# Performance work log

Hardware: AMD Instinct MI355X
Metric: run time of the kernel (lower is better)

The kernel has to match this reference:

```python
"""Hybrid streaming encoder trunk, one inference step: DEPTH layers run for two request groups that share every parameter array.

Layer (post-norm stream x, already LayerNorm-ed):
  proj = x @ w_in + b_in, whose columns are partitioned into
    [q_a | k_a | v_a | g_a | q_b | k_b | v_b | g_b | q_idx | k_idx | w_idx | r_a | r_b]
  branch A: stick-breaking attention (H_A heads, strictly causal per frame, no positional term) * silu(g_a)
  branch B: DSA sparse attention (indexer top-k over chunk-admissible keys, gathered multi-query softmax
            attention with the shared T5 relative-position bias) * silu(g_b)
  merged = sigmoid(r_a) * (y_a @ w_proj_a) + sigmoid(r_b) * (y_b @ w_proj_b)
  x <- LayerNorm(ALPHA * x + merged @ w_out)            (DeepNorm post-norm)

Inputs:
  x_prompt (BATCH, SEQ, D_MODEL), x_sample (DEC_BATCH, DEC_SEQ, D_MODEL)
  cache_sb_k, cache_sb_v   (DEPTH, DEC_BATCH, PAST_LEN, H_A, HD_A)
  cache_dsa_k, cache_dsa_v (DEPTH, DEC_BATCH, PAST_LEN, HD_B)
  cache_idx_k              (DEPTH, DEC_BATCH, PAST_LEN, D_IDX)
  weights: ln_in_g, ln_in_b (D_MODEL,); w_in (DEPTH, D_MODEL, D_IN); b_in (DEPTH, D_IN);
           w_proj_a (DEPTH, W_A, D_MODEL); w_proj_b (DEPTH, W_B, D_MODEL); w_out (DEPTH, D_MODEL, D_MODEL);
           ln_g, ln_b (DEPTH, D_MODEL); rel_bias (N_BUCKETS, H_B) shared by all layers.
Returns the tuple
  (y_prompt (BATCH, SEQ, D_MODEL), y_sample (DEC_BATCH, DEC_SEQ, D_MODEL),
   new_sb_k_p, new_sb_v_p (DEPTH, BATCH, SEQ, H_A, HD_A), new_dsa_k_p, new_dsa_v_p (DEPTH, BATCH, SEQ, HD_B),
   new_idx_k_p (DEPTH, BATCH, SEQ, D_IDX),
   new_sb_k_s, new_sb_v_s (DEPTH, DEC_BATCH, DEC_SEQ, H_A, HD_A), new_dsa_k_s, new_dsa_v_s (DEPTH, DEC_BATCH, DEC_SEQ, HD_B),
   new_idx_k_s (DEPTH, DEC_BATCH, DEC_SEQ, D_IDX))
"""
import math
import jax, jax.numpy as jnp
from jax import lax
import numpy as np

D_MODEL = 1024
BATCH = 32
SEQ = 2048
DEPTH = 4
DEC_BATCH = 8
DEC_SEQ = 64
PAST_LEN = 1024

CHUNK = 64
Q_BLOCK = 128
H_A = 8
HD_A = 64
W_A = H_A * HD_A
H_B = 8
HD_B = 64
W_B = H_B * HD_B
H_IDX = 8
D_IDX = 64
MAX_SELECT = 256
N_BUCKETS = 32
MAX_DISTANCE = 128
LN_EPS = 1e-5
ALPHA = (2 * DEPTH) ** 0.25
BETA = (8 * DEPTH) ** -0.25
SB_SCALE = HD_A ** -0.5
ATT_SCALE = HD_B ** -0.5
SPLIT_SIZES = (W_A, W_A, W_A, W_A, W_B, HD_B, HD_B, W_B, H_IDX * D_IDX, D_IDX, H_IDX, D_MODEL, D_MODEL)
D_IN = 4 * W_A + 2 * W_B + 2 * HD_B + H_IDX * D_IDX + D_IDX + H_IDX + 2 * D_MODEL


def layer_norm(x, g, b):
    xf = x.astype(jnp.float32)
    mu = jnp.mean(xf, axis=-1, keepdims=True)
    var = jnp.mean(jnp.square(xf - mu), axis=-1, keepdims=True)
    return ((xf - mu) * lax.rsqrt(var + LN_EPS) * g + b).astype(x.dtype)


def t5_bucket(rel):
    '''Bidirectional T5 bucket of rel = key_pos - query_pos (int32).'''
    half = N_BUCKETS // 2
    max_exact = half // 2
    n = jnp.abs(rel)
    n_f = jnp.maximum(n, 1).astype(jnp.float32)
    large = max_exact + (jnp.log(n_f / max_exact) / math.log(MAX_DISTANCE / max_exact)
                         * (half - max_exact)).astype(jnp.int32)
    large = jnp.minimum(large, half - 1)
    return jnp.where(rel > 0, half, 0) + jnp.where(n < max_exact, n, large)


def stick_breaking(q, k, v, q_pos, k_pos):
    '''q (B,T,H,d), k/v (B,L,H,d) -> (B,T,H,d).
    A[t,s] = sigmoid(z_ts) * prod_{s<j<t} (1 - sigmoid(z_tj)), s < t, in log space.'''
    z = jnp.einsum('bthd,bshd->bhts', q, k).astype(jnp.float32) * SB_SCALE
    before = k_pos[None, :] < q_pos[:, None]
    log_keep = jnp.where(before, jax.nn.log_sigmoid(-z), 0.0)
    later = lax.cumsum(log_keep, axis=3, reverse=True) - log_keep
    a = jnp.where(before, jnp.exp(jax.nn.log_sigmoid(z) + later), 0.0)
    return jnp.einsum('bhts,bshd->bthd', a.astype(v.dtype), v)


def sparse_attention(q, k, v, q_idx, w_idx, k_idx, q_pos, k_pos, rel_bias, n_select):
    '''DSA: q (B,T,H_B,HD_B), k/v (B,L,HD_B), q_idx (B,T,H_IDX,D_IDX), w_idx (B,T,H_IDX), k_idx (B,L,D_IDX).'''
    admissible = (k_pos[None, :] // CHUNK) <= (q_pos[:, None] // CHUNK)
    head_scores = jax.nn.relu(jnp.einsum('bthi,bsi->bths', q_idx, k_idx).astype(jnp.float32))
    index_score = jnp.einsum('bth,bths->bts', w_idx.astype(jnp.float32), head_scores)
    index_score = jnp.where(admissible[None], index_score, -jnp.inf)
    _, sel = lax.top_k(index_score, n_select)
    sel_pos = k_pos[sel]
    valid = (sel_pos // CHUNK) <= (q_pos[None, :, None] // CHUNK)
    gather = jax.vmap(lambda rows, idx: rows[idx])
    k_sel = gather(k, sel)
    v_sel = gather(v, sel)
    logits = jnp.einsum('bthd,btkd->bhtk', q, k_sel).astype(jnp.float32) * ATT_SCALE
    bias = rel_bias[t5_bucket(sel_pos - q_pos[None, :, None])]
    logits = logits + jnp.moveaxis(bias, 3, 1).astype(jnp.float32)
    logits = jnp.where(valid[:, None], logits, -jnp.inf)
    p = jax.nn.softmax(logits, axis=-1)
    return jnp.einsum('bhtk,btkd->bthd', p.astype(v.dtype), v_sel)


def _to_blocks(a):
    b, t = a.shape[:2]
    return jnp.moveaxis(a.reshape(b, t // Q_BLOCK, Q_BLOCK, *a.shape[2:]), 1, 0)


def _from_blocks(a):
    a = jnp.moveaxis(a, 0, 1)
    return a.reshape(a.shape[0], a.shape[1] * a.shape[2], *a.shape[3:])


def _blockwise(fn, q_arrays, q_pos):
    '''Apply fn to 128-query blocks (keys stay whole).'''
    xs = tuple(_to_blocks(a) for a in q_arrays) + (q_pos.reshape(-1, Q_BLOCK),)
    return _from_blocks(lax.map(lambda args: fn(*args), xs))


def _split_points():
    return [int(c) for c in np.cumsum(SPLIT_SIZES)[:-1]]


def trunk_layer(x, past, q_pos, k_pos, blocked, n_select, w_in, b_in, w_pa, w_pb, w_out, ln_g, ln_b, rel_bias):
    b, t, _ = x.shape
    proj = x @ w_in + b_in
    (q_a, k_a, v_a, g_a, q_b, k_b, v_b, g_b, q_i, k_i, w_i, r_a, r_b) = jnp.split(proj, _split_points(), axis=-1)
    q_a = q_a.reshape(b, t, H_A, HD_A)
    k_a = k_a.reshape(b, t, H_A, HD_A)
    v_a = v_a.reshape(b, t, H_A, HD_A)
    q_b = q_b.reshape(b, t, H_B, HD_B)
    q_i = q_i.reshape(b, t, H_IDX, D_IDX)
    new_rows = (k_a, v_a, k_b, v_b, k_i)
    if past is not None:
        k_a, v_a, k_b, v_b, k_i = (jnp.concatenate([p, n], axis=1) for p, n in zip(past, new_rows))
    if blocked:
        y_a = _blockwise(lambda qa, qp: stick_breaking(qa, k_a, v_a, qp, k_pos), (q_a,), q_pos)
        y_b = _blockwise(lambda qb, qi, wi, qp: sparse_attention(qb, k_b, v_b, qi, wi, k_i, qp, k_pos, rel_bias, n_select),
                         (q_b, q_i, w_i), q_pos)
    else:
        y_a = stick_breaking(q_a, k_a, v_a, q_pos, k_pos)
        y_b = sparse_attention(q_b, k_b, v_b, q_i, w_i, k_i, q_pos, k_pos, rel_bias, n_select)
    y_a = y_a.reshape(b, t, W_A) * jax.nn.silu(g_a)
    y_b = y_b.reshape(b, t, W_B) * jax.nn.silu(g_b)
    merged = jax.nn.sigmoid(r_a) * (y_a @ w_pa) + jax.nn.sigmoid(r_b) * (y_b @ w_pb)
    x = layer_norm(ALPHA * x + merged @ w_out, ln_g, ln_b)
    return x, new_rows


def setup_inputs(seed: int = 0) -> dict:
    key = jax.random.key(seed)
    ks = jax.random.split(key, 18)
    nrm = jax.random.normal
    f32 = jnp.float32
    col_scale = jnp.concatenate([jnp.full((n,), s, f32) for n, s in zip(
        SPLIT_SIZES, (1.0, 1.0, BETA, 1.0, 1.0, 1.0, BETA, 1.0, 1.0, 1.0, 1.0, 1.0, 1.0))])
    return {
        'x_prompt': nrm(ks[0], (BATCH, SEQ, D_MODEL), f32),
        'x_sample': nrm(ks[1], (DEC_BATCH, DEC_SEQ, D_MODEL), f32),
        'cache_sb_k': nrm(ks[2], (DEPTH, DEC_BATCH, PAST_LEN, H_A, HD_A), f32),
        'cache_sb_v': BETA * nrm(ks[3], (DEPTH, DEC_BATCH, PAST_LEN, H_A, HD_A), f32),
        'cache_dsa_k': nrm(ks[4], (DEPTH, DEC_BATCH, PAST_LEN, HD_B), f32),
        'cache_dsa_v': BETA * nrm(ks[5], (DEPTH, DEC_BATCH, PAST_LEN, HD_B), f32),
        'cache_idx_k': nrm(ks[6], (DEPTH, DEC_BATCH, PAST_LEN, D_IDX), f32),
        'ln_in_g': 1.0 + 0.02 * nrm(ks[7], (D_MODEL,), f32),
        'ln_in_b': 0.02 * nrm(ks[8], (D_MODEL,), f32),
        'w_in': nrm(ks[9], (DEPTH, D_MODEL, D_IN), f32) * (D_MODEL ** -0.5) * col_scale,
        'b_in': 0.02 * nrm(ks[10], (DEPTH, D_IN), f32),
        'w_proj_a': nrm(ks[11], (DEPTH, W_A, D_MODEL), f32) * (W_A ** -0.5),
        'w_proj_b': nrm(ks[12], (DEPTH, W_B, D_MODEL), f32) * (W_B ** -0.5),
        'w_out': nrm(ks[13], (DEPTH, D_MODEL, D_MODEL), f32) * (D_MODEL ** -0.5) * BETA,
        'ln_g': 1.0 + 0.02 * nrm(ks[14], (DEPTH, D_MODEL), f32),
        'ln_b': 0.02 * nrm(ks[15], (DEPTH, D_MODEL), f32),
        'rel_bias': 0.2 * nrm(ks[16], (N_BUCKETS, H_B), f32),
    }


def reference(x_prompt, x_sample, cache_sb_k, cache_sb_v, cache_dsa_k, cache_dsa_v, cache_idx_k,
              ln_in_g, ln_in_b, w_in, b_in, w_proj_a, w_proj_b, w_out, ln_g, ln_b, rel_bias):
    seq = x_prompt.shape[1]
    dec_seq = x_sample.shape[1]
    past_len = cache_sb_k.shape[2]
    pos_prompt = jnp.arange(seq, dtype=jnp.int32)
    pos_keys_s = jnp.arange(past_len + dec_seq, dtype=jnp.int32)
    pos_query_s = pos_keys_s[past_len:]
    n_sel_prompt = min(MAX_SELECT, seq // 4)
    n_sel_sample = min(MAX_SELECT, (past_len + dec_seq) // 4)
    hp = layer_norm(x_prompt, ln_in_g, ln_in_b)
    hs = layer_norm(x_sample, ln_in_g, ln_in_b)
    rows_p, rows_s = [], []
    for layer in range(DEPTH):
        weights = (w_in[layer], b_in[layer], w_proj_a[layer], w_proj_b[layer], w_out[layer],
                   ln_g[layer], ln_b[layer], rel_bias)
        hp, new_p = trunk_layer(hp, None, pos_prompt, pos_prompt, True, n_sel_prompt, *weights)
        past = (cache_sb_k[layer], cache_sb_v[layer], cache_dsa_k[layer], cache_dsa_v[layer], cache_idx_k[layer])
        hs, new_s = trunk_layer(hs, past, pos_query_s, pos_keys_s, False, n_sel_sample, *weights)
        rows_p.append(new_p)
        rows_s.append(new_s)
    new_sb_k_p, new_sb_v_p, new_dsa_k_p, new_dsa_v_p, new_idx_k_p = (jnp.stack(r) for r in zip(*rows_p))
    new_sb_k_s, new_sb_v_s, new_dsa_k_s, new_dsa_v_s, new_idx_k_s = (jnp.stack(r) for r in zip(*rows_s))
    return (hp, hs, new_sb_k_p, new_sb_v_p, new_dsa_k_p, new_dsa_v_p, new_idx_k_p,
            new_sb_k_s, new_sb_v_s, new_dsa_k_s, new_dsa_v_s, new_idx_k_s)
```

## Files before the change

kernel.hip:

```cpp
#include <hip/hip_runtime.h>
#include <hip/hip_cooperative_groups.h>
#include <cstdio>
#include <type_traits>
namespace cg = cooperative_groups;

#ifndef USE_COOP
#define USE_COOP 1
#endif

#define DI __device__ __forceinline__
typedef unsigned short bf16_t;
using bf16x8 = __attribute__((ext_vector_type(8))) short;
using bf16x4 = __attribute__((ext_vector_type(4))) short;
using f32x4  = __attribute__((ext_vector_type(4))) float;

constexpr int D_MODEL = 1024, BATCH = 32, SEQ = 2048, DEPTH = 4, DEC_BATCH = 8, DEC_SEQ = 64, PAST = 1024, LS = 1088;
constexpr int MP = BATCH * SEQ;
constexpr int MS = DEC_BATCH * DEC_SEQ;
constexpr int MT = MP + MS;
constexpr int D_IN = 5832, D_INP = 5888;
constexpr float LN_EPS = 1e-5f;
constexpr float ALPHA = 1.681792830507429f;
constexpr float SB_SCALE = 0.125f, ATT_SCALE = 0.125f;
constexpr int NTHREADS = 512, NWAVES = 8;
constexpr int LDS_S = 0, LDS_BM = 131072, LDS_BTAB = 139264, LDS_RB = 143360, LDS_SLOT = 144384, LDS_KI = 144448, LDS_BYTES = 162880;

constexpr size_t O_Y = 0, O_KAP = 67633152, O_VAP = 201850880, O_KBP = 336068608, O_VBP = 352845824, O_KIP = 369623040,
                 O_KAS = 386400256, O_VAS = 387448832, O_KBS = 388497408, O_VBS = 388628480, O_KIS = 388759552;
constexpr int OUT_TOTAL = 388890624;

struct Params {
  const float* x_prompt; const float* x_sample;
  const float* c_sb_k; const float* c_sb_v; const float* c_dsa_k; const float* c_dsa_v; const float* c_idx_k;
  const float* ln_in_g; const float* ln_in_b; const float* w_in; const float* b_in; const float* w_pa; const float* w_pb;
  const float* w_out; const float* ln_g; const float* ln_b; const float* rel_bias;
  float* out;
  bf16_t* Xb; bf16_t* QA; bf16_t* GA; bf16_t* GB; bf16_t* QB; bf16_t* QI;
  bf16_t* KAp; bf16_t* VATp; bf16_t* KAs; bf16_t* VATs;
  bf16_t* KBp; bf16_t* VBTp; bf16_t* KIp; bf16_t* KBs; bf16_t* VBTs; bf16_t* KIs;
  float* WI; bf16_t* RA; bf16_t* RB;
  bf16_t* WinT; bf16_t* WpaT; bf16_t* WpbT; bf16_t* WoutT;
  unsigned char* btab; int* ctr;
};

DI unsigned short f2bf(float x) { unsigned u = __float_as_uint(x); u += 0x7fffu + ((u >> 16) & 1u); return (unsigned short)(u >> 16); }
DI float bf2f(short h) { return __uint_as_float(((unsigned)(unsigned short)h) << 16); }
typedef __bf16 hbf16x2 __attribute__((ext_vector_type(2)));
typedef float f32x2v __attribute__((ext_vector_type(2)));
typedef unsigned u32x2v __attribute__((ext_vector_type(2)));
typedef unsigned u32x4v __attribute__((ext_vector_type(4)));
DI unsigned pk2(float lo, float hi) { f32x2v v; v.x = lo; v.y = hi; return __builtin_bit_cast(unsigned, __builtin_convertvector(v, hbf16x2)); }
DI bf16x4 pack4(float a, float b, float c, float d) { u32x2v u; u.x = pk2(a, b); u.y = pk2(c, d); return __builtin_bit_cast(bf16x4, u); }
DI bf16x8 pack8(const float (&e)[8]) { u32x4v u; u.x = pk2(e[0], e[1]); u.y = pk2(e[2], e[3]); u.z = pk2(e[4], e[5]); u.w = pk2(e[6], e[7]); return __builtin_bit_cast(bf16x8, u); }
DI bf16x8 ld8(const bf16_t* p) { return *reinterpret_cast<const bf16x8*>(p); }
DI bf16x4 ld4(const bf16_t* p) { return *reinterpret_cast<const bf16x4*>(p); }
DI void st4(bf16_t* p, bf16x4 v) { *reinterpret_cast<bf16x4*>(p) = v; }
DI f32x4 mfma16(bf16x8 a, bf16x8 b, f32x4 c) { return __builtin_amdgcn_mfma_f32_16x16x32_bf16(a, b, c, 0, 0, 0); }
DI int otid() { int t = threadIdx.x; asm volatile("" : "+v"(t)); return t; }
DI float sigmoidf_(float x) { return 1.f / (1.f + __expf(-x)); }
struct F2 { float lo, hi; };
DI F2 swap16(float x) { const unsigned u = __float_as_uint(x); auto r = __builtin_amdgcn_permlane16_swap(u, u, false, false); return F2{__uint_as_float(r[0]), __uint_as_float(r[1])}; }
DI F2 swap32(float x) { const unsigned u = __float_as_uint(x); auto r = __builtin_amdgcn_permlane32_swap(u, u, false, false); return F2{__uint_as_float(r[0]), __uint_as_float(r[1])}; }
DI float row_sum16(float x) {
  x += __uint_as_float(__builtin_amdgcn_update_dpp(0, __float_as_uint(x), 0xB1, 0xF, 0xF, true));
  x += __uint_as_float(__builtin_amdgcn_update_dpp(0, __float_as_uint(x), 0x4E, 0xF, 0xF, true));
  x += __uint_as_float(__builtin_amdgcn_update_dpp(0, __float_as_uint(x), 0x141, 0xF, 0xF, true));
  x += __uint_as_float(__builtin_amdgcn_update_dpp(0, __float_as_uint(x), 0x140, 0xF, 0xF, true));
  return x;
}
DI float wave_sum(float x) { x = row_sum16(x); F2 a = swap16(x); x = a.lo + a.hi; F2 b = swap32(x); return b.lo + b.hi; }
DI int hsum32(int x) {
  x += __builtin_amdgcn_update_dpp(0, x, 0xB1, 0xF, 0xF, true);
  x += __builtin_amdgcn_update_dpp(0, x, 0x4E, 0xF, 0xF, true);
  x += __builtin_amdgcn_update_dpp(0, x, 0x141, 0xF, 0xF, true);
  x += __builtin_amdgcn_update_dpp(0, x, 0x140, 0xF, 0xF, true);
  auto r = __builtin_amdgcn_permlane16_swap((unsigned)x, (unsigned)x, false, false);
  return (int)(r[0] + r[1]);
}
DI void gbar(unsigned* ctr, unsigned target) {
  asm volatile("s_waitcnt vmcnt(0)" ::: "memory");
  __syncthreads();
  if (threadIdx.x == 0) {
    __builtin_amdgcn_fence(__ATOMIC_RELEASE, "agent");
    asm volatile("s_waitcnt vmcnt(0)" ::: "memory");
    __hip_atomic_fetch_add(ctr, 1u, __ATOMIC_RELAXED, __HIP_MEMORY_SCOPE_AGENT);
    while (__hip_atomic_load(ctr, __ATOMIC_RELAXED, __HIP_MEMORY_SCOPE_AGENT) < target) __builtin_amdgcn_s_sleep(2);
    __builtin_amdgcn_fence(__ATOMIC_ACQUIRE, "agent");
    asm volatile("s_waitcnt vmcnt(0)" ::: "memory");
  }
  __syncthreads();
}

DI void ln_row_wave(const float* src, const float* g, const float* b, float* d32, bf16_t* db, int lane) {
  float4 v[4]; float s = 0.f;
#pragma unroll
  for (int i = 0; i < 4; ++i) { v[i] = reinterpret_cast<const float4*>(src)[lane + 64 * i]; s += v[i].x + v[i].y + v[i].z + v[i].w; }
  s = wave_sum(s);
  const float mu = s * (1.f / 1024.f);
  float q = 0.f;
#pragma unroll
  for (int i = 0; i < 4; ++i) { float a = v[i].x - mu, bb = v[i].y - mu, c = v[i].z - mu, d = v[i].w - mu; q += a * a + bb * bb + c * c + d * d; }
  q = wave_sum(q);
  const float rstd = rsqrtf(q * (1.f / 1024.f) + LN_EPS);
#pragma unroll
  for (int i = 0; i < 4; ++i) {
    float4 gg = reinterpret_cast<const float4*>(g)[lane + 64 * i], bb = reinterpret_cast<const float4*>(b)[lane + 64 * i];
    float4 o;
    o.x = (v[i].x - mu) * rstd * gg.x + bb.x; o.y = (v[i].y - mu) * rstd * gg.y + bb.y;
    o.z = (v[i].z - mu) * rstd * gg.z + bb.z; o.w = (v[i].w - mu) * rstd * gg.w + bb.w;
    reinterpret_cast<float4*>(d32)[lane + 64 * i] = o;
    st4(db + 4 * (lane + 64 * i), pack4(o.x, o.y, o.z, o.w));
  }
}

DI void tconv_tile(const float* src, int ldsrc, int K, bf16_t* dst, int n0, int k0, bool winmap, float* tile) {
  const int tid = otid();
#pragma unroll
  for (int rr = 0; rr < 8; ++rr) {
    const int kl = rr * 8 + (tid >> 6), nl = tid & 63, np = n0 + nl;
    int n = np; bool ok = true;
    if (winmap) { if (np >= 3840) n = np - 56; else if (np >= 3784) ok = false; }
    tile[kl * 65 + nl] = ok ? src[(size_t)(k0 + kl) * ldsrc + n] : 0.f;
  }
  __syncthreads();
#pragma unroll
  for (int rr = 0; rr < 8; ++rr) {
    const int nl = rr * 8 + (tid >> 6), kl = tid & 63;
    dst[(size_t)(n0 + nl) * K + k0 + kl] = f2bf(tile[kl * 65 + nl]);
  }
  __syncthreads();
}

DI void convert_layer(const Params& p, int l, char* smem) {
  float* tile = reinterpret_cast<float*>(smem);
  const int G = gridDim.x;
  for (int it = blockIdx.x; it < 1984; it += G) {
    if (it < 1472) { int nt = it >> 4, kt = it & 15; tconv_tile(p.w_in + (size_t)l * 1024 * D_IN, D_IN, 1024, p.WinT, nt * 64, kt * 64, true, tile); }
    else if (it < 1600) { int i = it - 1472; int nt = i >> 3, kt = i & 7; tconv_tile(p.w_pa + (size_t)l * 512 * 1024, 1024, 512, p.WpaT, nt * 64, kt * 64, false, tile); }
    else if (it < 1728) { int i = it - 1600; int nt = i >> 3, kt = i & 7; tconv_tile(p.w_pb + (size_t)l * 512 * 1024, 1024, 512, p.WpbT, nt * 64, kt * 64, false, tile); }
    else { int i = it - 1728; int nt = i >> 4, kt = i & 15; tconv_tile(p.w_out + (size_t)l * 1024 * 1024, 1024, 1024, p.WoutT, nt * 64, kt * 64, false, tile); }
  }
  const int gtid = blockIdx.x * NTHREADS + otid(), gn = G * NTHREADS;
#pragma unroll 4
  for (int idx = gtid; idx < 8 * 1024 * 512; idx += gn) {
    int b = idx >> 19, rem = idx & ((1 << 19) - 1);
    p.KAs[(size_t)b * LS * 512 + rem] = f2bf(p.c_sb_k[(size_t)l * 8 * 1024 * 512 + idx]);
  }
#pragma unroll 4
  for (int idx = gtid; idx < 8 * 512 * 1024; idx += gn) {
    int b = idx >> 19, hd = (idx >> 10) & 511, t = idx & 1023;
    p.VATs[((size_t)b * 512 + hd) * LS + t] = f2bf(p.c_sb_v[(((size_t)l * 8 + b) * 1024 + t) * 512 + hd]);
  }
  for (int idx = gtid; idx < 8 * 1024 * 64; idx += gn) {
    int b = idx >> 16, rem = idx & 65535;
    p.KBs[(size_t)b * LS * 64 + rem] = f2bf(p.c_dsa_k[(size_t)l * 8 * 65536 + idx]);
    p.KIs[(size_t)b * LS * 64 + rem] = f2bf(p.c_idx_k[(size_t)l * 8 * 65536 + idx]);
    int d = (idx >> 10) & 63, t = idx & 1023;
    p.VBTs[((size_t)b * 64 + d) * LS + t] = f2bf(p.c_dsa_v[(((size_t)l * 8 + b) * 1024 + t) * 64 + d]);
  }
}

DI void phase_prologue(const Params& p, char* smem) {
  const int tid = otid(), lane = tid & 63;
  if (blockIdx.x == 0 && tid < 16) p.ctr[tid] = 0;
  for (int i = blockIdx.x * NTHREADS + tid; i < 4096; i += gridDim.x * NTHREADS) {
    int rel = i - 2047; int n = rel < 0 ? -rel : rel;
    float nf = (float)(n > 1 ? n : 1);
    int large = 8 + (int)(logf(nf / 8.f) / 2.7725887f * 8.f);
    large = large < 15 ? large : 15;
    int bk = (rel > 0 ? 16 : 0) + (n < 8 ? n : large);
    p.btab[i] = (unsigned char)bk;
  }
  for (int row = blockIdx.x * NWAVES + (tid >> 6); row < MT; row += gridDim.x * NWAVES) {
    const float* src = row < MP ? p.x_prompt + (size_t)row * 1024 : p.x_sample + (size_t)(row - MP) * 1024;
    ln_row_wave(src, p.ln_in_g, p.ln_in_b, p.out + (size_t)row * 1024, p.Xb + (size_t)row * 1024, lane);
  }
  convert_layer(p, 0, smem);
}


namespace pg8 {
#define PG8_LAS __attribute__((address_space(3)))
constexpr int BM = 256, BK = 64, HALF = 128, HTB = HALF * BK * 2, STAGE_BYTES = 8 * HTB, NXCD = 8, WGM = 8;
DI int lds_byte(int r, int c) { const int st = (r >> 4) * 2 + (c >> 5), rr = r & 15, cc = c & 31, ob = rr * 64 + cc * 2; return st * 1024 + (ob ^ (((ob >> 9) & 1) << 5)); }
DI void stage_rc(int b, int& R, int& C) { const int st = b / 1024, sb = b % 1024, swz = sb ^ (((sb >> 9) & 1) << 5); R = (st >> 1) * 16 + swz / 64; C = (st & 1) * 32 + (swz % 64) / 2; }
DI int perm32(int rho) { const int n = rho >> 4, i = rho & 15; return 8 * (i >> 2) + 4 * n + (i & 3); }
struct Unit { int pm, pn; };
struct Gemm { const bf16_t* A; const bf16_t* Bt; int M, N, K; };
struct StaticOrder {
    int nM, nN, nwg, G, c;
    DI void init(int M, int N, int G_, int c_) { nM = M / BM; nN = N / BM; nwg = nM * nN; G = G_; c = c_; }
    DI bool next(int i, Unit& u) const {
        const long L = (long)i * G + c; if (L >= nwg) return false;
        int wgid = (int)L; { const int q = nwg / NXCD, r = nwg % NXCD, xcd = wgid % NXCD, off = wgid / NXCD; wgid = (xcd < r ? xcd * (q + 1) : r * (q + 1) + (xcd - r) * q) + off; }
        const int nig = WGM * nN, gid = wgid / nig, fm = gid * WGM, gsz = (nM - fm) < WGM ? (nM - fm) : WGM;
        u.pm = fm + ((wgid % nig) % gsz); u.pn = (wgid % nig) / gsz; return true;
    }
    DI void a_ready(const Unit&) const {}
    DI void done(const Unit&) const {}
};
template <class Epi, class Sched>
__device__ __forceinline__ void gemm_phase(PG8_LAS unsigned char* lds, const Gemm g, const Sched& S, const Epi& E) {
    const int tid = otid(), wid = __builtin_amdgcn_readfirstlane(tid >> 6), lane = tid & 63, wr = wid >> 2, wc = wid & 3, fr = lane & 15, fq = lane >> 4;
    const int K = g.K, nt = K / BK;
    unsigned voffA[2], voffB[2];
#pragma unroll
    for (int i = 0; i < 2; ++i) { int R, C; stage_rc(tid * 16 + i * 8192, R, C); const int Rb = Epi::PERM ? ((R & ~31) + perm32(R & 31)) : R;
        voffA[i] = (unsigned)(R * K + C) * 2u; voffB[i] = (unsigned)(Rb * K + C) * 2u; }
    const size_t kstep = (size_t)(BK * 2);
    const size_t hstep = (size_t)HALF * K * 2;
    const size_t tstep = 2 * hstep;
    const unsigned ldsw = (unsigned)wid * 1024u;
    const int aoff = lds_byte(wr * 64 + fr, fq * 8), boff = lds_byte(wc * 32 + fr, fq * 8);
#define PG8_SA(b, h) (((b) * 2 + (h)) * HTB)
#define PG8_SB(b, h) ((4 + (b) * 2 + (h)) * HTB)
#define PG8_STAGE(bufoff, gbase, voff) do { _Pragma("unroll") for (int _i = 0; _i < 2; ++_i) \
        __builtin_amdgcn_global_load_lds((const unsigned*)((const char*)(gbase) + (voff)[_i]), (PG8_LAS unsigned*)(lds + (bufoff) + ldsw + _i * 8192), 16, 0, 0); } while (0)
#define PG8_LDA(dst, b, h) do { _Pragma("unroll") for (int m = 0; m < 4; ++m) _Pragma("unroll") for (int k = 0; k < 2; ++k) dst[m][k] = *(const PG8_LAS bf16x8*)(lds + PG8_SA(b, h) + aoff + m * 2048 + k * 1024); } while (0)
#define PG8_LDB(dst, b, h) do { _Pragma("unroll") for (int n = 0; n < 2; ++n) _Pragma("unroll") for (int k = 0; k < 2; ++k) dst[n][k] = *(const PG8_LAS bf16x8*)(lds + PG8_SB(b, h) + boff + n * 2048 + k * 1024); } while (0)
#define PG8_MMA(ai, bj, At, Bt) do { __builtin_amdgcn_s_setprio(1); _Pragma("unroll") for (int m = 0; m < 4; ++m) _Pragma("unroll") for (int n = 0; n < 2; ++n) _Pragma("unroll") for (int k = 0; k < 2; ++k) \
        acc[ai][bj][m][n] = __builtin_amdgcn_mfma_f32_16x16x32_bf16(Bt[n][k], At[m][k], acc[ai][bj][m][n], 0, 0, 0); __builtin_amdgcn_s_setprio(0); } while (0)
#define PG8_WAIT_V(n) asm volatile("s_waitcnt vmcnt(" #n ")" ::: "memory")
#define PG8_WAIT_L(n) asm volatile("s_waitcnt lgkmcnt(" #n ")" ::: "memory")
#define PG8_BAR __builtin_amdgcn_s_barrier()
#define PG8_SCHED __builtin_amdgcn_sched_barrier(0)
    Unit cur, nxt; int ui = 0;
    if (!S.next(0, cur)) return;
    f32x4 acc[2][2][4][2];
#pragma unroll
    for (int a = 0; a < 2; ++a)
#pragma unroll
        for (int b = 0; b < 2; ++b)
#pragma unroll
            for (int m = 0; m < 4; ++m)
#pragma unroll
                for (int n = 0; n < 2; ++n) acc[a][b][m][n] = (f32x4){0.f, 0.f, 0.f, 0.f};
    bf16x8 At[4][2], B0[2][2], B1[2][2];
    const char* cA = (const char*)g.A + (size_t)cur.pm * tstep; const char* cB = (const char*)g.Bt + (size_t)cur.pn * tstep;
    S.a_ready(cur);
    PG8_STAGE(PG8_SB(0, 0), cB, voffB); PG8_STAGE(PG8_SA(0, 0), cA, voffA); PG8_STAGE(PG8_SB(0, 1), cB + hstep, voffB); PG8_STAGE(PG8_SA(0, 1), cA + hstep, voffA);
    if (wr == 1) PG8_BAR;
    PG8_WAIT_V(4); PG8_BAR;
    PG8_STAGE(PG8_SB(1, 0), cB + kstep, voffB); PG8_STAGE(PG8_SA(1, 0), cA + kstep, voffA); PG8_STAGE(PG8_SB(1, 1), cB + hstep + kstep, voffB);
    PG8_WAIT_V(6); PG8_BAR;
    for (;;) {
        const bool has_next = S.next(ui + 1, nxt);
        const char* nA = has_next ? (const char*)g.A + (size_t)nxt.pm * tstep : cA; const char* nB = has_next ? (const char*)g.Bt + (size_t)nxt.pn * tstep : cB;
        for (int t = 0; t < nt; t += 2) {
            const bool last = (t == nt - 2);
            const char* a1 = cA + (size_t)(t + 1) * kstep;
            const char* a2 = last ? nA : cA + (size_t)(t + 2) * kstep; const char* b2 = last ? nB : cB + (size_t)(t + 2) * kstep;
            const char* a3 = a2 + kstep; const char* b3 = b2 + kstep;
            if (last && has_next) S.a_ready(nxt);
            PG8_LDB(B0, 0, 0); PG8_SCHED; PG8_LDA(At, 0, 0); PG8_STAGE(PG8_SA(1, 1), a1 + hstep, voffA);
            PG8_WAIT_L(8); PG8_BAR; PG8_WAIT_L(0); PG8_MMA(0, 0, At, B0); PG8_BAR; PG8_SCHED;
            PG8_LDB(B1, 0, 1); PG8_STAGE(PG8_SB(0, 0), b2, voffB);
            PG8_BAR; PG8_WAIT_L(0); PG8_MMA(0, 1, At, B1); PG8_BAR;
            PG8_LDA(At, 0, 1); PG8_STAGE(PG8_SA(0, 0), a2, voffA);
            PG8_BAR; PG8_WAIT_L(0); PG8_MMA(1, 0, At, B0); PG8_BAR; PG8_SCHED;
            PG8_STAGE(PG8_SB(0, 1), b2 + hstep, voffB);
            PG8_WAIT_V(6); PG8_BAR; PG8_MMA(1, 1, At, B1); PG8_BAR;
            PG8_LDB(B0, 1, 0); PG8_SCHED; PG8_LDA(At, 1, 0); PG8_STAGE(PG8_SA(0, 1), a2 + hstep, voffA);
            PG8_WAIT_L(8); PG8_BAR; PG8_WAIT_L(0); PG8_MMA(0, 0, At, B0); PG8_BAR; PG8_SCHED;
            PG8_LDB(B1, 1, 1); PG8_STAGE(PG8_SB(1, 0), b3, voffB);
            PG8_BAR; PG8_WAIT_L(0); PG8_MMA(0, 1, At, B1); PG8_BAR;
            PG8_LDA(At, 1, 1); PG8_STAGE(PG8_SA(1, 0), a3, voffA);
            PG8_BAR; PG8_WAIT_L(0); PG8_MMA(1, 0, At, B0); PG8_BAR; PG8_SCHED;
            PG8_STAGE(PG8_SB(1, 1), b3 + hstep, voffB);
            PG8_WAIT_V(6); PG8_BAR; PG8_MMA(1, 1, At, B1); PG8_BAR;
        }
        if constexpr (!Epi::AFTER_DRAIN) { E(acc, cur, wr, wc, fr, fq); S.done(cur); }
        if (!has_next) break;
#pragma unroll
        for (int a = 0; a < 2; ++a)
#pragma unroll
            for (int b = 0; b < 2; ++b)
#pragma unroll
                for (int m = 0; m < 4; ++m)
#pragma unroll
                    for (int n = 0; n < 2; ++n) acc[a][b][m][n] = (f32x4){0.f, 0.f, 0.f, 0.f};
        cur = nxt; cA = nA; cB = nB; ++ui;
    }
    PG8_WAIT_V(0);
    if (wr == 0) PG8_BAR;
    PG8_BAR;
    if constexpr (Epi::AFTER_DRAIN) { E.fused(acc, cur, wr, wc, fr, fq, lds, wid, lane); S.done(cur); }
#undef PG8_SA
#undef PG8_SB
#undef PG8_STAGE
#undef PG8_LDA
#undef PG8_LDB
#undef PG8_MMA
#undef PG8_WAIT_V
#undef PG8_WAIT_L
#undef PG8_BAR
#undef PG8_SCHED
}
}

DI bf16x4 pack4v(const f32x4 v) { return pack4(v[0], v[1], v[2], v[3]); }

constexpr size_t al256(size_t x) { return (x + 255) & ~(size_t)255; }
constexpr size_t OFF_XB = 0;
constexpr size_t OFF_QA = OFF_XB + al256((size_t)MT * 1024 * 2);
constexpr size_t OFF_GA = OFF_QA + al256((size_t)MT * 512 * 2);
constexpr size_t OFF_GB = OFF_GA + al256((size_t)MT * 512 * 2);
constexpr size_t OFF_QB = OFF_GB + al256((size_t)MT * 512 * 2);
constexpr size_t OFF_QI = OFF_QB + al256((size_t)MT * 512 * 2);
constexpr size_t OFF_KAP = OFF_QI + al256((size_t)MT * 512 * 2);
constexpr size_t OFF_VATP = OFF_KAP + al256((size_t)MP * 512 * 2);
constexpr size_t OFF_KAS = OFF_VATP + al256((size_t)MP * 512 * 2);
constexpr size_t OFF_VATS = OFF_KAS + al256((size_t)8 * LS * 512 * 2);
constexpr size_t OFF_KBP = OFF_VATS + al256((size_t)8 * LS * 512 * 2);
constexpr size_t OFF_VBTP = OFF_KBP + al256((size_t)MP * 64 * 2);
constexpr size_t OFF_KIP = OFF_VBTP + al256((size_t)MP * 64 * 2);
constexpr size_t OFF_KBS = OFF_KIP + al256((size_t)MP * 64 * 2);
constexpr size_t OFF_VBTS = OFF_KBS + al256((size_t)8 * LS * 64 * 2);
constexpr size_t OFF_KIS = OFF_VBTS + al256((size_t)8 * LS * 64 * 2);
constexpr size_t OFF_WI = OFF_KIS + al256((size_t)8 * LS * 64 * 2);
constexpr size_t OFF_RA = OFF_WI + al256((size_t)MT * 8 * 4);
constexpr size_t OFF_RB = OFF_RA + al256((size_t)MT * 1024 * 2);

struct EpiProj {
  static constexpr bool PERM = false, AFTER_DRAIN = false;
  const Params& p; int layer;
  template <int GRP>
  DI void run(const f32x4 (&acc)[2][2][4][2], const pg8::Unit& u, int wr, int wc, int fr, int fq) const {
    constexpr int T = GRP ? LS : SEQ;
    const float* bin = p.b_in + (size_t)layer * D_IN;
    char* ws = reinterpret_cast<char*>(p.Xb);
#pragma unroll
    for (int bj = 0; bj < 2; ++bj) {
      const int nt = 2 * u.pn + bj;
      f32x4 bias[2];
#pragma unroll
      for (int n = 0; n < 2; ++n) {
        const int np = nt * 128 + 32 * wc + 16 * n + 4 * fq;
        bias[n] = f32x4{0.f, 0.f, 0.f, 0.f};
        if (np < 3784) bias[n] = *reinterpret_cast<const f32x4*>(bin + np);
        else if (np >= 3840) bias[n] = *reinterpret_cast<const f32x4*>(bin + np - 56);
      }
      const bool simple = (nt < 4) || (nt >= 12 && nt < 20) || (nt >= 21 && nt < 29) || (nt >= 30);
      if (simple) {
        size_t off; int ld, c0, act;
        if (nt < 4) { off = OFF_QA; ld = 512; c0 = nt * 128; act = 0; }
        else if (nt < 16) { off = OFF_GA; ld = 512; c0 = (nt - 12) * 128; act = 1; }
        else if (nt < 20) { off = OFF_QB; ld = 512; c0 = (nt - 16) * 128; act = 0; }
        else if (nt < 25) { off = OFF_GB; ld = 512; c0 = (nt - 21) * 128; act = 1; }
        else if (nt < 29) { off = OFF_QI; ld = 512; c0 = (nt - 25) * 128; act = 0; }
        else if (nt < 38) { off = OFF_RA; ld = 1024; c0 = (nt - 30) * 128; act = 2; }
        else { off = OFF_RB; ld = 1024; c0 = (nt - 38) * 128; act = 2; }
        bf16_t* dst = reinterpret_cast<bf16_t*>(ws + off) + c0 + 32 * wc + 4 * fq;
#pragma unroll
        for (int ai = 0; ai < 2; ++ai)
#pragma unroll
          for (int m = 0; m < 4; ++m) {
            int row = u.pm * 256 + 128 * ai + 64 * wr + 16 * m + fr;
            asm volatile("" : "+v"(row));
            bf16_t* rp = dst + (size_t)row * ld;
#pragma unroll
            for (int n = 0; n < 2; ++n) {
              f32x4 v = acc[ai][bj][m][n] + bias[n];
              if (act != 0) {
#pragma unroll
                for (int j = 0; j < 4; ++j) { const float sg = sigmoidf_(v[j]); v[j] = (act == 1) ? v[j] * sg : sg; }
              }
              st4(rp + 16 * n, pack4v(v));
            }
          }
      } else {
#pragma unroll
        for (int ai = 0; ai < 2; ++ai)
#pragma unroll
          for (int m = 0; m < 4; ++m) {
            int row = u.pm * 256 + 128 * ai + 64 * wr + 16 * m + fr;
            asm volatile("" : "+v"(row));
            int bb, tt;
            if (!GRP) { bb = row >> 11; tt = row & 2047; } else { const int ms = row - MP; bb = ms >> 6; tt = PAST + (ms & 63); }
            const size_t orow = GRP ? (size_t)layer * MS + (row - MP) : (size_t)layer * MP + row;
#pragma unroll
            for (int n = 0; n < 2; ++n) {
              int ct = 32 * wc + 16 * n + 4 * fq;
              asm volatile("" : "+v"(ct));
              const f32x4 v = acc[ai][bj][m][n] + bias[n];
              if (nt < 8) {
                const int c = (nt - 4) * 128 + ct;
                *reinterpret_cast<f32x4*>(p.out + (GRP ? O_KAS : O_KAP) + orow * 512 + c) = v;
                bf16_t* kd = GRP ? p.KAs + ((size_t)bb * LS + tt) * 512 + c : p.KAp + (size_t)row * 512 + c;
                st4(kd, pack4v(v));
              } else if (nt < 12) {
                const int c = (nt - 8) * 128 + ct;
                *reinterpret_cast<f32x4*>(p.out + (GRP ? O_VAS : O_VAP) + orow * 512 + c) = v;
                bf16_t* vd = (GRP ? p.VATs : p.VATp) + ((size_t)bb * 512 + c) * T + tt;
                vd[0] = f2bf(v[0]); vd[T] = f2bf(v[1]); vd[2 * T] = f2bf(v[2]); vd[3 * T] = f2bf(v[3]);
              } else if (nt == 20) {
                if (wc < 2) {
                  *reinterpret_cast<f32x4*>(p.out + (GRP ? O_KBS : O_KBP) + orow * 64 + ct) = v;
                  st4((GRP ? p.KBs : p.KBp) + ((size_t)bb * T + tt) * 64 + ct, pack4v(v));
                } else {
                  const int c = ct - 64;
                  *reinterpret_cast<f32x4*>(p.out + (GRP ? O_VBS : O_VBP) + orow * 64 + c) = v;
                  bf16_t* vd = (GRP ? p.VBTs : p.VBTp) + ((size_t)bb * 64 + c) * T + tt;
                  vd[0] = f2bf(v[0]); vd[T] = f2bf(v[1]); vd[2 * T] = f2bf(v[2]); vd[3 * T] = f2bf(v[3]);
                }
              } else {
                if (wc < 2) {
                  *reinterpret_cast<f32x4*>(p.out + (GRP ? O_KIS : O_KIP) + orow * 64 + ct) = v;
                  st4((GRP ? p.KIs : p.KIp) + ((size_t)bb * T + tt) * 64 + ct, pack4v(v));
                } else if (ct < 72) {
                  *reinterpret_cast<f32x4*>(p.WI + (size_t)row * 8 + (ct - 64)) = v;
                }
              }
            }
          }
      }
    }
  }
  DI void operator()(const f32x4 (&acc)[2][2][4][2], const pg8::Unit& u, int wr, int wc, int fr, int fq) const {
    if (u.pm < MP / 256) run<0>(acc, u, wr, wc, fr, fq); else run<1>(acc, u, wr, wc, fr, fq);
  }
};

template <int MODE>
struct EpiTail {
  static constexpr bool PERM = false, AFTER_DRAIN = false;
  const Params& p;
  DI void operator()(const f32x4 (&acc)[2][2][4][2], const pg8::Unit& u, int wr, int wc, int fr, int fq) const {
    bf16_t* MERGED = p.GA;
#pragma unroll
    for (int ai = 0; ai < 2; ++ai)
#pragma unroll
      for (int m = 0; m < 4; ++m) {
        const int row = u.pm * 256 + 128 * ai + 64 * wr + 16 * m + fr;
#pragma unroll
        for (int bj = 0; bj < 2; ++bj)
#pragma unroll
          for (int n = 0; n < 2; ++n) {
            const size_t idx = (size_t)row * 1024 + u.pn * 256 + 128 * bj + 32 * wc + 16 * n + 4 * fq;
            const f32x4 a = acc[ai][bj][m][n];
            if (MODE == 0) {
              const bf16x4 g = ld4(p.RA + idx);
              st4(MERGED + idx, pack4(bf2f(g[0]) * a[0], bf2f(g[1]) * a[1], bf2f(g[2]) * a[2], bf2f(g[3]) * a[3]));
            } else if (MODE == 1) {
              const bf16x4 g = ld4(p.RB + idx); const bf16x4 o = ld4(MERGED + idx);
              st4(MERGED + idx, pack4(bf2f(o[0]) + bf2f(g[0]) * a[0], bf2f(o[1]) + bf2f(g[1]) * a[1], bf2f(o[2]) + bf2f(g[2]) * a[2], bf2f(o[3]) + bf2f(g[3]) * a[3]));
            } else {
              f32x4 x = *reinterpret_cast<const f32x4*>(p.out + idx);
              x = x * ALPHA + a;
              *reinterpret_cast<f32x4*>(p.out + idx) = x;
            }
          }
      }
  }
};

DI void phase_proj(const Params& p, int layer, char* smem) {
  pg8::Gemm g{p.Xb, p.WinT, MT, D_INP, 1024};
  pg8::StaticOrder S; S.init(MT, D_INP, gridDim.x, blockIdx.x);
  EpiProj E{p, layer};
  pg8::gemm_phase<EpiProj, pg8::StaticOrder>((PG8_LAS unsigned char*)smem, g, S, E);
}
DI void phase_merge_a(const Params& p, char* smem) {
  pg8::Gemm g{p.QA, p.WpaT, MT, 1024, 512};
  pg8::StaticOrder S; S.init(MT, 1024, gridDim.x, blockIdx.x);
  EpiTail<0> E{p};
  pg8::gemm_phase<EpiTail<0>, pg8::StaticOrder>((PG8_LAS unsigned char*)smem, g, S, E);
}
DI void phase_merge_b(const Params& p, char* smem) {
  pg8::Gemm g{p.QB, p.WpbT, MT, 1024, 512};
  pg8::StaticOrder S; S.init(MT, 1024, gridDim.x, blockIdx.x);
  EpiTail<1> E{p};
  pg8::gemm_phase<EpiTail<1>, pg8::StaticOrder>((PG8_LAS unsigned char*)smem, g, S, E);
}
DI void phase_out(const Params& p, char* smem) {
  pg8::Gemm g{p.GA, p.WoutT, MT, 1024, 1024};
  pg8::StaticOrder S; S.init(MT, 1024, gridDim.x, blockIdx.x);
  EpiTail<2> E{p};
  pg8::gemm_phase<EpiTail<2>, pg8::StaticOrder>((PG8_LAS unsigned char*)smem, g, S, E);
}

template <int grp>
DI void sb_item(const Params& p, int b, int h, int t0) {
  const int tid = otid(), w = tid >> 6, lane = tid & 63, c = lane & 15, q4 = lane >> 4;
  const int T = grp ? LS : SEQ;
  const int qpos0 = grp ? PAST + t0 : t0;
  const int m0 = grp ? MP + b * DEC_SEQ + t0 : b * SEQ + t0;
  const bf16_t* Kb = (grp ? p.KAs : p.KAp) + (size_t)b * T * 512 + h * 64;
  const bf16_t* VTb = (grp ? p.VATs : p.VATp) + (size_t)(b * 8 + h) * 64 * T;
  const bf16_t* qp = p.QA + (size_t)(m0 + c) * 512 + h * 64 + q4 * 8;
  const bf16x8 qf0 = ld8(qp), qf1 = ld8(qp + 32);
  const int qpos = qpos0 + c;
  float R = 0.f;
  f32x4 O[4];
#pragma unroll
  for (int dt = 0; dt < 4; ++dt) O[dt] = f32x4{0.f, 0.f, 0.f, 0.f};
  bf16x8 kfA[2][2], vfA[4], kfB[2][2], vfB[4];
  auto loadkv = [&](int kb, bf16x8 (&kf)[2][2], bf16x8 (&vf)[4]) {
    const int s0 = kb * 32;
#pragma unroll
    for (int kt = 0; kt < 2; ++kt) { const bf16_t* kp = Kb + (size_t)(s0 + 16 * kt + c) * 512 + q4 * 8; kf[kt][0] = ld8(kp); kf[kt][1] = ld8(kp + 32); }
#pragma unroll
    for (int dt = 0; dt < 4; ++dt) {
      const bf16_t* vp = VTb + (size_t)(16 * dt + c) * T + s0 + 4 * q4;
      bf16x4 lo = ld4(vp), hi = ld4(vp + 16);
      vf[dt] = __builtin_shufflevector(lo, hi, 0, 1, 2, 3, 4, 5, 6, 7);
    }
  };
  auto comp = [&](int kb, const bf16x8 (&kf)[2][2], const bf16x8 (&vf)[4]) -> bool {
    const int s0 = kb * 32;
    f32x4 z[2];
#pragma unroll
    for (int kt = 0; kt < 2; ++kt) {
      z[kt] = mfma16(kf[kt][0], qf0, f32x4{0.f, 0.f, 0.f, 0.f});
      z[kt] = mfma16(kf[kt][1], qf1, z[kt]);
    }
    float lk[2][4], ls[2][4]; bool bf[2][4];
#pragma unroll
    for (int kt = 0; kt < 2; ++kt)
#pragma unroll
      for (int r = 0; r < 4; ++r) {
        const int key = s0 + 16 * kt + 4 * q4 + r;
        const bool before = key < qpos;
        const float zz = z[kt][r] * SB_SCALE;
        const float sp = fmaxf(zz, 0.f) + __logf(1.f + __expf(-fabsf(zz)));
        bf[kt][r] = before; lk[kt][r] = before ? -sp : 0.f; ls[kt][r] = zz - sp;
      }
    const float T1 = (lk[1][0] + lk[1][1]) + (lk[1][2] + lk[1][3]);
    const float T0 = (lk[0][0] + lk[0][1]) + (lk[0][2] + lk[0][3]);
    const F2 x1 = swap16(T1), x0 = swap16(T0);
    const float p1 = x1.lo + x1.hi, p0 = x0.lo + x0.hi;
    const F2 y1 = swap32(p1), y0 = swap32(p0);
    const float H1 = ((q4 & 1) ? 0.f : x1.hi) + ((q4 & 2) ? 0.f : y1.hi);
    const float H0 = ((q4 & 1) ? 0.f : x0.hi) + ((q4 & 2) ? 0.f : y0.hi);
    const float TT1 = y1.lo + y1.hi, TT0 = y0.lo + y0.hi;
    float a[2][4];
    { float ac = R + H1;
#pragma unroll
      for (int r = 3; r >= 0; --r) { a[1][r] = bf[1][r] ? __expf(ls[1][r] + ac) : 0.f; ac += lk[1][r]; } }
    { float ac = R + TT1 + H0;
#pragma unroll
      for (int r = 3; r >= 0; --r) { a[0][r] = bf[0][r] ? __expf(ls[0][r] + ac) : 0.f; ac += lk[0][r]; } }
    R = R + TT1 + TT0;
    const float ae[8] = {a[0][0], a[0][1], a[0][2], a[0][3], a[1][0], a[1][1], a[1][2], a[1][3]};
    const bf16x8 pf = pack8(ae);
#pragma unroll
    for (int dt = 0; dt < 4; ++dt) O[dt] = mfma16(vf[dt], pf, O[dt]);
    return __ballot(R > -50.f) == 0ull;
  };
  {
    int kb = (qpos0 + 14) >> 5;
    loadkv(kb, kfA, vfA);
    while (true) {
      if (kb >= 1) loadkv(kb - 1, kfB, vfB);
      if (comp(kb, kfA, vfA) || kb == 0) break;
      --kb;
      if (kb >= 1) loadkv(kb - 1, kfA, vfA);
      if (comp(kb, kfB, vfB) || kb == 0) break;
      --kb;
    }
  }
#pragma unroll
  for (int dt = 0; dt < 4; ++dt) {
    const size_t off = (size_t)(m0 + c) * 512 + h * 64 + dt * 16 + 4 * q4;
    const bf16x4 g = ld4(p.GA + off);
    st4(p.QA + off, pack4(O[dt][0] * bf2f(g[0]), O[dt][1] * bf2f(g[1]), O[dt][2] * bf2f(g[2]), O[dt][3] * bf2f(g[3])));
  }
}

template <int NK>
DI void topk_round(const float* Sh, int n_adm, int half, int l32, unsigned* bmrow) {
  unsigned key[NK];
#pragma unroll
  for (int i = 0; i < NK; ++i) {
    const int s = 32 * i + l32;
    const unsigned u = __float_as_uint(Sh[s]);
    const unsigned k = (u & 0x80000000u) ? ~u : (u | 0x80000000u);
    key[i] = (s < n_adm) ? k : 0u;
  }
  unsigned tau = 1u; int need = 0; bool done = true;
  if (n_adm > 256) {
    tau = 0u; done = false;
    for (int bit = 31; bit >= 0; --bit) {
      const unsigned cand = tau | (1u << bit);
      int cnt = 0;
#pragma unroll
      for (int i = 0; i < NK; ++i) cnt += (key[i] >= cand) ? 1 : 0;
      cnt = hsum32(cnt);
      if (!done && cnt >= 256) tau = cand;
      if (cnt == 256) done = true;
      if (__ballot(!done) == 0ull) break;
    }
  }
  unsigned w0 = 0u, w1 = 0u;
  if (__ballot(!done) == 0ull) {
#pragma unroll
    for (int i = 0; i < NK; ++i) {
      const unsigned long long msel = __ballot(key[i] >= tau);
      const unsigned wsel = half ? (unsigned)(msel >> 32) : (unsigned)msel;
      if (i < 32) { if (l32 == i) w0 = wsel; } else { if (l32 == i - 32) w1 = wsel; }
    }
  } else {
    int cgt = 0;
#pragma unroll
    for (int i = 0; i < NK; ++i) cgt += (key[i] > tau) ? 1 : 0;
    cgt = hsum32(cgt);
    need = 256 - cgt;
    int Rk = 0; const unsigned below = (1u << l32) - 1u;
#pragma unroll
    for (int i = 0; i < NK; ++i) {
      const bool eq = key[i] == tau, gt = key[i] > tau;
      const unsigned long long me = __ballot(eq);
      const unsigned hm = half ? (unsigned)(me >> 32) : (unsigned)me;
      const int rank = Rk + __popc(hm & below);
      const bool sel = done ? (key[i] >= tau) : (gt || (eq && rank < need));
      Rk += __popc(hm);
      const unsigned long long msel = __ballot(sel);
      const unsigned wsel = half ? (unsigned)(msel >> 32) : (unsigned)msel;
      if (i < 32) { if (l32 == i) w0 = wsel; } else { if (l32 == i - 32) w1 = wsel; }
    }
  }
  bmrow[l32] = w0;
  if (NK > 32) bmrow[32 + l32] = w1;
}

template <int grp>
DI void dsa_item(const Params& p, int b, int tile32, char* smem) {
  const int tid = otid(), w = tid >> 6, lane = tid & 63, c = lane & 15, q4 = lane >> 4, half = lane >> 5, l32 = lane & 31;
  float* S = reinterpret_cast<float*>(smem) + w * 4096;
  unsigned* bm = reinterpret_cast<unsigned*>(smem + LDS_BM);
  const unsigned char* btab = reinterpret_cast<const unsigned char*>(smem + LDS_BTAB);
  const float* rb = reinterpret_cast<const float*>(smem + LDS_RB);
  const int T = grp ? LS : SEQ;
  const int t0 = tile32 * 32;
  const int qpos0 = grp ? PAST + t0 : t0;
  const int m0 = grp ? MP + b * DEC_SEQ + t0 : b * SEQ + t0;
  const int n_adm = grp ? LS : ((qpos0 >> 6) + 1) * 64;
  const bf16_t* KIb = (grp ? p.KIs : p.KIp) + (size_t)b * T * 64;
  const bf16_t* KBb = (grp ? p.KBs : p.KBp) + (size_t)b * T * 64;
  const bf16_t* VBTb = (grp ? p.VBTs : p.VBTp) + (size_t)b * 64 * T;

  for (int rnd = 0; rnd < 2; ++rnd) {
    const int qa = 4 * w + 2 * rnd;
    {
      const int tlA = c >> 3, hA = c & 7;
      const bf16_t* qip = p.QI + (size_t)(m0 + qa + tlA) * 512 + hA * 64 + q4 * 8;
      const bf16x8 af0 = ld8(qip), af1 = ld8(qip + 32);
      const int tlC = q4 >> 1;
      const float4 wv = *reinterpret_cast<const float4*>(p.WI + (size_t)(m0 + qa + tlC) * 8 + 4 * (q4 & 1));
      const int nch = n_adm >> 6;
      char* kis = smem + LDS_KI;
      const int lrow = tid >> 3, lseg = tid & 7;
      bf16x8 pre = ld8(KIb + (size_t)lrow * 64 + lseg * 8);
      *reinterpret_cast<bf16x8*>(kis + lrow * 144 + lseg * 16) = pre;
      __syncthreads();
      for (int ch = 0; ch < nch; ++ch) {
        const bool more = ch + 1 < nch;
        if (more) pre = ld8(KIb + (size_t)((ch + 1) * 64 + lrow) * 64 + lseg * 8);
        const char* cur = kis + (ch & 1) * 9216;
#pragma unroll
        for (int u = 0; u < 4; ++u) {
          const char* rp = cur + (u * 16 + c) * 144 + q4 * 16;
          const bf16x8 b0 = *reinterpret_cast<const bf16x8*>(rp), b1 = *reinterpret_cast<const bf16x8*>(rp + 64);
          f32x4 C = mfma16(af0, b0, f32x4{0.f, 0.f, 0.f, 0.f});
          C = mfma16(af1, b1, C);
          const float part = wv.x * fmaxf(C[0], 0.f) + wv.y * fmaxf(C[1], 0.f) + wv.z * fmaxf(C[2], 0.f) + wv.w * fmaxf(C[3], 0.f);
          const F2 pr = swap16(part); const float full = pr.lo + pr.hi;
          if ((q4 & 1) == 0) S[tlC * 2048 + (ch * 4 + u) * 16 + c] = full;
        }
        if (more) *reinterpret_cast<bf16x8*>(kis + ((ch + 1) & 1) * 9216 + lrow * 144 + lseg * 16) = pre;
        __syncthreads();
      }
    }
    {
      const float* Sh = S + half * 2048;
      unsigned* bmrow = bm + (qa + half) * 64;
      const int nreg = n_adm >> 5;
      if (nreg <= 16) topk_round<16>(Sh, n_adm, half, l32, bmrow);
      else if (nreg <= 32) topk_round<32>(Sh, n_adm, half, l32, bmrow);
      else if (nreg <= 48) topk_round<48>(Sh, n_adm, half, l32, bmrow);
      else topk_round<64>(Sh, n_adm, half, l32, bmrow);
    }
    __syncthreads();
  }

  {
    const int tl = c >> 3, h = c & 7;
    bf16x8 qf[2][2]; int qposc[2], qrow[2], qloc[2];
#pragma unroll
    for (int ct = 0; ct < 2; ++ct) {
      qloc[ct] = 4 * w + 2 * ct + tl; qrow[ct] = m0 + qloc[ct]; qposc[ct] = qpos0 + qloc[ct];
      const bf16_t* qp = p.QB + (size_t)qrow[ct] * 512 + h * 64 + q4 * 8;
      qf[ct][0] = ld8(qp); qf[ct][1] = ld8(qp + 32);
    }
    f32x4 O[2][4]; float mrun[2] = {-1e30f, -1e30f}, lrun[2] = {0.f, 0.f};
#pragma unroll
    for (int ct = 0; ct < 2; ++ct)
#pragma unroll
      for (int dt = 0; dt < 4; ++dt) O[ct][dt] = f32x4{0.f, 0.f, 0.f, 0.f};
    const int nkb = n_adm >> 5;
    const float farbias = rb[15 * 8 + h];
    auto compkv = [&](auto FAR, int kb, const bf16x8 (&kf)[2][2], const bf16x8 (&vf)[4]) {
      constexpr bool far = decltype(FAR)::value;
      const int s0 = kb * 32;
#pragma unroll
      for (int ct = 0; ct < 2; ++ct) {
        f32x4 z0 = mfma16(kf[0][0], qf[ct][0], f32x4{0.f, 0.f, 0.f, 0.f}); z0 = mfma16(kf[0][1], qf[ct][1], z0);
        f32x4 z1 = mfma16(kf[1][0], qf[ct][0], f32x4{0.f, 0.f, 0.f, 0.f}); z1 = mfma16(kf[1][1], qf[ct][1], z1);
        const unsigned word = bm[qloc[ct] * 64 + kb];
        float zz[8]; bool bt[8]; float bmx = -1e30f;
#pragma unroll
        for (int e = 0; e < 8; ++e) {
          const int kt = e >> 2, r = e & 3;
          const int off = 16 * kt + 4 * q4 + r;
          float bias = farbias;
          if (!far) { const int rel = s0 + off - qposc[ct]; const int bk = btab[rel + 2047]; bias = rb[bk * 8 + h]; }
          const float zv = (kt ? z1[r] : z0[r]) * ATT_SCALE + bias;
          bt[e] = (word >> off) & 1u;
          zz[e] = bt[e] ? zv : -1e30f;
          bmx = fmaxf(bmx, zz[e]);
        }
        { const F2 m16 = swap16(bmx); bmx = fmaxf(m16.lo, m16.hi); const F2 m32 = swap32(bmx); bmx = fmaxf(m32.lo, m32.hi); }
        const float mnew = fmaxf(mrun[ct], bmx);
        const float sc = __expf(mrun[ct] - mnew);
        float ps = 0.f; float pe[8];
#pragma unroll
        for (int e = 0; e < 8; ++e) { pe[e] = bt[e] ? __expf(zz[e] - mnew) : 0.f; ps += pe[e]; }
        lrun[ct] = lrun[ct] * sc + ps; mrun[ct] = mnew;
        const bf16x8 pf = pack8(pe);
#pragma unroll
        for (int dt = 0; dt < 4; ++dt) { O[ct][dt] *= sc; O[ct][dt] = mfma16(vf[dt], pf, O[ct][dt]); }
      }
    };
    int nfar = (qpos0 - 159) >= 0 ? ((qpos0 - 159) >> 5) + 1 : 0;
    nfar = nfar < nkb ? nfar : nkb;
    char* kd = smem; char* vd = smem + 9216;
    const bool isK = tid < 256; const int t2 = tid & 255;
    const int krow = t2 >> 3, kseg = t2 & 7, vrow = t2 >> 2, vseg = t2 & 3;
    auto gload = [&](int kb) -> bf16x8 {
      const int s0 = kb * 32;
      return isK ? ld8(KBb + (size_t)(s0 + krow) * 64 + kseg * 8) : ld8(VBTb + (size_t)vrow * T + s0 + vseg * 8);
    };
    auto lstore = [&](int buf, const bf16x8 v) {
      if (isK) *reinterpret_cast<bf16x8*>(kd + buf * 4608 + krow * 144 + kseg * 16) = v;
      else *reinterpret_cast<bf16x8*>(vd + buf * 5120 + vrow * 80 + vseg * 16) = v;
    };
    bf16x8 pre = gload(0);
    lstore(0, pre);
    __syncthreads();
    for (int kb = 0; kb < nkb; ++kb) {
      const bool more = kb + 1 < nkb;
      if (more) pre = gload(kb + 1);
      const char* kc = kd + (kb & 1) * 4608; const char* vc = vd + (kb & 1) * 5120;
      bf16x8 kf[2][2], vf[4];
#pragma unroll
      for (int kt = 0; kt < 2; ++kt)
#pragma unroll
        for (int kk = 0; kk < 2; ++kk) kf[kt][kk] = *reinterpret_cast<const bf16x8*>(kc + (16 * kt + c) * 144 + kk * 64 + q4 * 16);
#pragma unroll
      for (int dt = 0; dt < 4; ++dt) {
        const char* vp = vc + (16 * dt + c) * 80 + q4 * 8;
        const bf16x4 lo = *reinterpret_cast<const bf16x4*>(vp), hi = *reinterpret_cast<const bf16x4*>(vp + 32);
        vf[dt] = __builtin_shufflevector(lo, hi, 0, 1, 2, 3, 4, 5, 6, 7);
      }
      if (kb < nfar) compkv(std::true_type{}, kb, kf, vf); else compkv(std::false_type{}, kb, kf, vf);
      if (more) lstore((kb + 1) & 1, pre);
      __syncthreads();
    }
#pragma unroll
    for (int ct = 0; ct < 2; ++ct) {
      float lt = lrun[ct]; { const F2 a = swap16(lt); lt = a.lo + a.hi; const F2 b = swap32(lt); lt = b.lo + b.hi; }
      const float inv = 1.f / lt;
#pragma unroll
      for (int dt = 0; dt < 4; ++dt) {
        const size_t off = (size_t)qrow[ct] * 512 + h * 64 + dt * 16 + 4 * q4;
        const bf16x4 g = ld4(p.GB + off);
        st4(p.QB + off, pack4(O[ct][dt][0] * inv * bf2f(g[0]), O[ct][dt][1] * inv * bf2f(g[1]), O[ct][dt][2] * inv * bf2f(g[2]), O[ct][dt][3] * inv * bf2f(g[3])));
      }
    }
  }
  __syncthreads();
}

DI void phase_attn(const Params& p, int layer, char* smem) {
  const int tid = otid();
  for (int i = tid; i < 4096; i += NTHREADS) smem[LDS_BTAB + i] = (char)p.btab[i];
  if (tid < 256) reinterpret_cast<float*>(smem + LDS_RB)[tid] = p.rel_bias[tid];
  __syncthreads();
  int* slot = reinterpret_cast<int*>(smem + LDS_SLOT);
  const int w = tid >> 6;
  const int total = 16 + 2048 + 32 + 4096;
  if (tid == 0) *slot = atomicAdd(&p.ctr[layer], 1);
  __syncthreads();
  int item = *slot;
  while (item < total) {
    int nxt = 0;
    if (tid == 0) nxt = atomicAdd(&p.ctr[layer], 1);
    if (item < 16) dsa_item<1>(p, item >> 1, item & 1, smem);
    else if (item < 2064) { const int i = item - 16; dsa_item<0>(p, i >> 6, 63 - (i & 63), smem); }
    else if (item < 2096) { const int i = item - 2064; sb_item<1>(p, i >> 2, 2 * (i & 3) + (w >> 2), (w & 3) * 16); }
    else { const int i = item - 2096; const int tile = 15 - (i >> 8), bh = i & 255; sb_item<0>(p, bh >> 3, bh & 7, tile * 128 + w * 16); }
    __syncthreads();
    if (tid == 0) *slot = nxt;
    __syncthreads();
    item = *slot;
  }
}

DI void phase_ln(const Params& p, int layer, char* smem) {
  const int tid = otid(), lane = tid & 63;
  for (int row = blockIdx.x * NWAVES + (tid >> 6); row < MT; row += gridDim.x * NWAVES)
    ln_row_wave(p.out + (size_t)row * 1024, p.ln_g + layer * 1024, p.ln_b + layer * 1024, p.out + (size_t)row * 1024, p.Xb + (size_t)row * 1024, lane);
  if (layer + 1 < DEPTH) convert_layer(p, layer + 1, smem);
}

__global__ void __launch_bounds__(512, 2) mega_kernel(Params p) {
  extern __shared__ __attribute__((aligned(16))) char smem[];
  cg::grid_group grid = cg::this_grid();
  phase_prologue(p, smem);
  grid.sync();
  unsigned* bar = reinterpret_cast<unsigned*>(p.ctr + 8);
  unsigned nb = 0; const unsigned G = gridDim.x;
#pragma nounroll
  for (int l = 0; l < DEPTH; ++l) {
    phase_proj(p, l, smem);
    gbar(bar, ++nb * G);
    phase_attn(p, l, smem);
    gbar(bar, ++nb * G);
    phase_merge_a(p, smem);
    gbar(bar, ++nb * G);
    phase_merge_b(p, smem);
    gbar(bar, ++nb * G);
    phase_out(p, smem);
    gbar(bar, ++nb * G);
    phase_ln(p, l, smem);
    if (l + 1 < DEPTH) gbar(bar, ++nb * G);
  }
}

#if !USE_COOP
__global__ void __launch_bounds__(512, 2) phase_kernel(Params p, int phase, int layer) {
  extern __shared__ __attribute__((aligned(16))) char smem[];
  if (phase == 0) phase_prologue(p, smem);
  else if (phase == 1) phase_proj(p, layer, smem);
  else if (phase == 2) phase_attn(p, layer, smem);
  else if (phase == 3) phase_merge_a(p, smem);
  else if (phase == 4) phase_merge_b(p, smem);
  else if (phase == 5) phase_out(p, smem);
  else phase_ln(p, layer, smem);
}

#endif

extern "C" void kernel_launch(void* const* d_in, const int* in_sizes, int n_in, void* d_out, int out_size, void* d_ws, size_t ws_size, hipStream_t stream) {
  static int grid_blocks = 0;
  if (grid_blocks == 0) {
    if (n_in != 17 || out_size != OUT_TOTAL) { fprintf(stderr, "kernel_launch: unexpected shapes n_in=%d out=%d\n", n_in, out_size); grid_blocks = -1; return; }
    int dev = 0, cus = 0, per_cu = 0;
    hipGetDevice(&dev);
    hipDeviceGetAttribute(&cus, hipDeviceAttributeMultiprocessorCount, dev);
    hipFuncSetAttribute((const void*)mega_kernel, hipFuncAttributeMaxDynamicSharedMemorySize, LDS_BYTES);
#if !USE_COOP
    hipFuncSetAttribute((const void*)phase_kernel, hipFuncAttributeMaxDynamicSharedMemorySize, LDS_BYTES);
#endif
    hipOccupancyMaxActiveBlocksPerMultiprocessor(&per_cu, (const void*)mega_kernel, NTHREADS, LDS_BYTES);
    if (per_cu < 1) per_cu = 1;
    if (per_cu > 1) per_cu = 1;
    grid_blocks = cus * per_cu;
    fprintf(stderr, "kernel_launch: cus=%d per_cu=%d grid=%d ws=%zu\n", cus, per_cu, grid_blocks, ws_size);
  }
  if (grid_blocks < 0) return;
  Params p{};
  p.x_prompt = (const float*)d_in[0]; p.x_sample = (const float*)d_in[1];
  p.c_sb_k = (const float*)d_in[2]; p.c_sb_v = (const float*)d_in[3]; p.c_dsa_k = (const float*)d_in[4]; p.c_dsa_v = (const float*)d_in[5]; p.c_idx_k = (const float*)d_in[6];
  p.ln_in_g = (const float*)d_in[7]; p.ln_in_b = (const float*)d_in[8]; p.w_in = (const float*)d_in[9]; p.b_in = (const float*)d_in[10];
  p.w_pa = (const float*)d_in[11]; p.w_pb = (const float*)d_in[12]; p.w_out = (const float*)d_in[13]; p.ln_g = (const float*)d_in[14]; p.ln_b = (const float*)d_in[15];
  p.rel_bias = (const float*)d_in[16];
  p.out = (float*)d_out;
  char* ws = (char*)d_ws; size_t off = 0;
  auto take = [&](size_t bytes) { char* r = ws + off; off += (bytes + 255) & ~(size_t)255; return r; };
  p.Xb = (bf16_t*)take((size_t)MT * 1024 * 2);
  p.QA = (bf16_t*)take((size_t)MT * 512 * 2);
  p.GA = (bf16_t*)take((size_t)MT * 512 * 2);
  p.GB = (bf16_t*)take((size_t)MT * 512 * 2);
  p.QB = (bf16_t*)take((size_t)MT * 512 * 2);
  p.QI = (bf16_t*)take((size_t)MT * 512 * 2);
  p.KAp = (bf16_t*)take((size_t)MP * 512 * 2);
  p.VATp = (bf16_t*)take((size_t)MP * 512 * 2);
  p.KAs = (bf16_t*)take((size_t)8 * LS * 512 * 2);
  p.VATs = (bf16_t*)take((size_t)8 * LS * 512 * 2);
  p.KBp = (bf16_t*)take((size_t)MP * 64 * 2);
  p.VBTp = (bf16_t*)take((size_t)MP * 64 * 2);
  p.KIp = (bf16_t*)take((size_t)MP * 64 * 2);
  p.KBs = (bf16_t*)take((size_t)8 * LS * 64 * 2);
  p.VBTs = (bf16_t*)take((size_t)8 * LS * 64 * 2);
  p.KIs = (bf16_t*)take((size_t)8 * LS * 64 * 2);
  p.WI = (float*)take((size_t)MT * 8 * 4);
  p.RA = (bf16_t*)take((size_t)MT * 1024 * 2);
  p.RB = (bf16_t*)take((size_t)MT * 1024 * 2);
  p.WinT = (bf16_t*)take((size_t)D_INP * 1024 * 2);
  p.WpaT = (bf16_t*)take((size_t)1024 * 512 * 2);
  p.WpbT = (bf16_t*)take((size_t)1024 * 512 * 2);
  p.WoutT = (bf16_t*)take((size_t)1024 * 1024 * 2);
  p.btab = (unsigned char*)take(4096);
  p.ctr = (int*)take(256);
  if ((size_t)((char*)p.QA - ws) != OFF_QA || (size_t)((char*)p.GA - ws) != OFF_GA || (size_t)((char*)p.GB - ws) != OFF_GB || (size_t)((char*)p.QB - ws) != OFF_QB ||
      (size_t)((char*)p.QI - ws) != OFF_QI || (size_t)((char*)p.RA - ws) != OFF_RA || (size_t)((char*)p.RB - ws) != OFF_RB) { fprintf(stderr, "kernel_launch: workspace offset mismatch\n"); return; }
  if (off > ws_size) { fprintf(stderr, "kernel_launch: workspace too small: need %zu have %zu\n", off, ws_size); return; }
#if USE_COOP
  void* args[] = {&p};
  hipError_t e = hipLaunchCooperativeKernel((const void*)mega_kernel, dim3(grid_blocks), dim3(NTHREADS), args, LDS_BYTES, stream);
  if (e != hipSuccess) fprintf(stderr, "cooperative launch failed: %s (grid %d)\n", hipGetErrorString(e), grid_blocks);
#else
  hipLaunchKernelGGL(phase_kernel, dim3(grid_blocks), dim3(NTHREADS), LDS_BYTES, stream, p, 0, 0);
  for (int l = 0; l < DEPTH; ++l)
    for (int ph = 1; ph <= 6; ++ph) hipLaunchKernelGGL(phase_kernel, dim3(grid_blocks), dim3(NTHREADS), LDS_BYTES, stream, p, ph, l);
#endif
}
```

Baseline: 12.17 ms.

## Collapse workspace pointers to offsets, pair LayerNorm rows, restructure epilogues and top-k

Replaces the per-buffer pointers in Params with a single workspace base plus compile-time offsets, which cuts kernel-argument and scalar-register pressure. LayerNorm now handles two rows per wave for more memory-level parallelism. The projection epilogue reads the bias from LDS and writes wider 16-byte packed stores through a permuted column mapping. The DSA indexer top-k is reworked to use 16-bit scores. One grid barrier between the two merge phases is removed, and sigmoid uses a hardware reciprocal. Risks include correctness of the removed barrier and of the permuted layout and reduced-precision top-k scores.

```diff
diff --git a/kernel.hip b/kernel.hip
--- a/kernel.hip
+++ b/kernel.hip
@@ -29,18 +29,40 @@
                  O_KAS = 386400256, O_VAS = 387448832, O_KBS = 388497408, O_VBS = 388628480, O_KIS = 388759552;
 constexpr int OUT_TOTAL = 388890624;
 
+constexpr size_t al256(size_t x) { return (x + 255) & ~(size_t)255; }
+constexpr size_t OFF_XB = 0;
+constexpr size_t OFF_QA = OFF_XB + al256((size_t)MT * 1024 * 2);
+constexpr size_t OFF_GA = OFF_QA + al256((size_t)MT * 512 * 2);
+constexpr size_t OFF_GB = OFF_GA + al256((size_t)MT * 512 * 2);
+constexpr size_t OFF_QB = OFF_GB + al256((size_t)MT * 512 * 2);
+constexpr size_t OFF_QI = OFF_QB + al256((size_t)MT * 512 * 2);
+constexpr size_t OFF_KAP = OFF_QI + al256((size_t)MT * 512 * 2);
+constexpr size_t OFF_VATP = OFF_KAP + al256((size_t)MP * 512 * 2);
+constexpr size_t OFF_KAS = OFF_VATP + al256((size_t)MP * 512 * 2);
+constexpr size_t OFF_VATS = OFF_KAS + al256((size_t)8 * LS * 512 * 2);
+constexpr size_t OFF_KBP = OFF_VATS + al256((size_t)8 * LS * 512 * 2);
+constexpr size_t OFF_VBTP = OFF_KBP + al256((size_t)MP * 64 * 2);
+constexpr size_t OFF_KIP = OFF_VBTP + al256((size_t)MP * 64 * 2);
+constexpr size_t OFF_KBS = OFF_KIP + al256((size_t)MP * 64 * 2);
+constexpr size_t OFF_VBTS = OFF_KBS + al256((size_t)8 * LS * 64 * 2);
+constexpr size_t OFF_KIS = OFF_VBTS + al256((size_t)8 * LS * 64 * 2);
+constexpr size_t OFF_WI = OFF_KIS + al256((size_t)8 * LS * 64 * 2);
+constexpr size_t OFF_RA = OFF_WI + al256((size_t)MT * 8 * 4);
+constexpr size_t OFF_RB = OFF_RA + al256((size_t)MT * 1024 * 2);
+constexpr size_t OFF_WINT = OFF_RB + al256((size_t)MT * 1024 * 2);
+constexpr size_t OFF_WPAT = OFF_WINT + al256((size_t)D_INP * 1024 * 2);
+constexpr size_t OFF_WPBT = OFF_WPAT + al256((size_t)1024 * 512 * 2);
+constexpr size_t OFF_WOUTT = OFF_WPBT + al256((size_t)1024 * 512 * 2);
+constexpr size_t OFF_BTAB = OFF_WOUTT + al256((size_t)1024 * 1024 * 2);
+constexpr size_t OFF_CTR = OFF_BTAB + 4096;
+constexpr size_t OFF_END = OFF_CTR + 256;
+
 struct Params {
   const float* x_prompt; const float* x_sample;
   const float* c_sb_k; const float* c_sb_v; const float* c_dsa_k; const float* c_dsa_v; const float* c_idx_k;
   const float* ln_in_g; const float* ln_in_b; const float* w_in; const float* b_in; const float* w_pa; const float* w_pb;
   const float* w_out; const float* ln_g; const float* ln_b; const float* rel_bias;
-  float* out;
-  bf16_t* Xb; bf16_t* QA; bf16_t* GA; bf16_t* GB; bf16_t* QB; bf16_t* QI;
-  bf16_t* KAp; bf16_t* VATp; bf16_t* KAs; bf16_t* VATs;
-  bf16_t* KBp; bf16_t* VBTp; bf16_t* KIp; bf16_t* KBs; bf16_t* VBTs; bf16_t* KIs;
-  float* WI; bf16_t* RA; bf16_t* RB;
-  bf16_t* WinT; bf16_t* WpaT; bf16_t* WpbT; bf16_t* WoutT;
-  unsigned char* btab; int* ctr;
+  float* out; char* ws;
 };
 
 DI unsigned short f2bf(float x) { unsigned u = __float_as_uint(x); u += 0x7fffu + ((u >> 16) & 1u); return (unsigned short)(u >> 16); }
@@ -57,7 +79,8 @@
 DI void st4(bf16_t* p, bf16x4 v) { *reinterpret_cast<bf16x4*>(p) = v; }
 DI f32x4 mfma16(bf16x8 a, bf16x8 b, f32x4 c) { return __builtin_amdgcn_mfma_f32_16x16x32_bf16(a, b, c, 0, 0, 0); }
 DI int otid() { int t = threadIdx.x; asm volatile("" : "+v"(t)); return t; }
-DI float sigmoidf_(float x) { return 1.f / (1.f + __expf(-x)); }
+DI int osg(int v) { asm volatile("" : "+s"(v)); return v; }
+DI float sigmoidf_(float x) { return __builtin_amdgcn_rcpf(1.f + __expf(-x)); }
 struct F2 { float lo, hi; };
 DI F2 swap16(float x) { const unsigned u = __float_as_uint(x); auto r = __builtin_amdgcn_permlane16_swap(u, u, false, false); return F2{__uint_as_float(r[0]), __uint_as_float(r[1])}; }
 DI F2 swap32(float x) { const unsigned u = __float_as_uint(x); auto r = __builtin_amdgcn_permlane32_swap(u, u, false, false); return F2{__uint_as_float(r[0]), __uint_as_float(r[1])}; }
@@ -80,7 +103,7 @@
 DI void gbar(unsigned* ctr, unsigned target) {
   asm volatile("s_waitcnt vmcnt(0)" ::: "memory");
   __syncthreads();
-  if (threadIdx.x == 0) {
+  if (otid() == 0) {
     __builtin_amdgcn_fence(__ATOMIC_RELEASE, "agent");
     asm volatile("s_waitcnt vmcnt(0)" ::: "memory");
     __hip_atomic_fetch_add(ctr, 1u, __ATOMIC_RELAXED, __HIP_MEMORY_SCOPE_AGENT);
@@ -113,6 +136,33 @@
   }
 }
 
+DI void ln_rows2(const float* s0, const float* s1, const float* g, const float* b, float* d0, bf16_t* db0, float* d1, bf16_t* db1, int lane) {
+  float4 v0[4], v1[4]; float a0 = 0.f, a1 = 0.f;
+#pragma unroll
+  for (int i = 0; i < 4; ++i) { v0[i] = reinterpret_cast<const float4*>(s0)[lane + 64 * i]; v1[i] = reinterpret_cast<const float4*>(s1)[lane + 64 * i]; }
+#pragma unroll
+  for (int i = 0; i < 4; ++i) { a0 += v0[i].x + v0[i].y + v0[i].z + v0[i].w; a1 += v1[i].x + v1[i].y + v1[i].z + v1[i].w; }
+  a0 = wave_sum(a0); a1 = wave_sum(a1);
+  const float mu0 = a0 * (1.f / 1024.f), mu1 = a1 * (1.f / 1024.f);
+  float q0 = 0.f, q1 = 0.f;
+#pragma unroll
+  for (int i = 0; i < 4; ++i) {
+    { float a = v0[i].x - mu0, bb = v0[i].y - mu0, c = v0[i].z - mu0, d = v0[i].w - mu0; q0 += a * a + bb * bb + c * c + d * d; }
+    { float a = v1[i].x - mu1, bb = v1[i].y - mu1, c = v1[i].z - mu1, d = v1[i].w - mu1; q1 += a * a + bb * bb + c * c + d * d; }
+  }
+  q0 = wave_sum(q0); q1 = wave_sum(q1);
+  const float r0 = rsqrtf(q0 * (1.f / 1024.f) + LN_EPS), r1 = rsqrtf(q1 * (1.f / 1024.f) + LN_EPS);
+#pragma unroll
+  for (int i = 0; i < 4; ++i) {
+    const float4 gg = reinterpret_cast<const float4*>(g)[lane + 64 * i], bb = reinterpret_cast<const float4*>(b)[lane + 64 * i];
+    float4 o;
+    o.x = (v0[i].x - mu0) * r0 * gg.x + bb.x; o.y = (v0[i].y - mu0) * r0 * gg.y + bb.y; o.z = (v0[i].z - mu0) * r0 * gg.z + bb.z; o.w = (v0[i].w - mu0) * r0 * gg.w + bb.w;
+    reinterpret_cast<float4*>(d0)[lane + 64 * i] = o; st4(db0 + 4 * (lane + 64 * i), pack4(o.x, o.y, o.z, o.w));
+    o.x = (v1[i].x - mu1) * r1 * gg.x + bb.x; o.y = (v1[i].y - mu1) * r1 * gg.y + bb.y; o.z = (v1[i].z - mu1) * r1 * gg.z + bb.z; o.w = (v1[i].w - mu1) * r1 * gg.w + bb.w;
+    reinterpret_cast<float4*>(d1)[lane + 64 * i] = o; st4(db1 + 4 * (lane + 64 * i), pack4(o.x, o.y, o.z, o.w));
+  }
+}
+
 DI void tconv_tile(const float* src, int ldsrc, int K, bf16_t* dst, int n0, int k0, bool winmap, float* tile) {
   const int tid = otid();
 #pragma unroll
@@ -135,45 +185,52 @@
   float* tile = reinterpret_cast<float*>(smem);
   const int G = gridDim.x;
   for (int it = blockIdx.x; it < 1984; it += G) {
-    if (it < 1472) { int nt = it >> 4, kt = it & 15; tconv_tile(p.w_in + (size_t)l * 1024 * D_IN, D_IN, 1024, p.WinT, nt * 64, kt * 64, true, tile); }
-    else if (it < 1600) { int i = it - 1472; int nt = i >> 3, kt = i & 7; tconv_tile(p.w_pa + (size_t)l * 512 * 1024, 1024, 512, p.WpaT, nt * 64, kt * 64, false, tile); }
-    else if (it < 1728) { int i = it - 1600; int nt = i >> 3, kt = i & 7; tconv_tile(p.w_pb + (size_t)l * 512 * 1024, 1024, 512, p.WpbT, nt * 64, kt * 64, false, tile); }
-    else { int i = it - 1728; int nt = i >> 4, kt = i & 15; tconv_tile(p.w_out + (size_t)l * 1024 * 1024, 1024, 1024, p.WoutT, nt * 64, kt * 64, false, tile); }
+    if (it < 1472) { int nt = it >> 4, kt = it & 15; tconv_tile(p.w_in + (size_t)l * 1024 * D_IN, D_IN, 1024, (reinterpret_cast<bf16_t*>(p.ws + OFF_WINT)), nt * 64, kt * 64, true, tile); }
+    else if (it < 1600) { int i = it - 1472; int nt = i >> 3, kt = i & 7; tconv_tile(p.w_pa + (size_t)l * 512 * 1024, 1024, 512, (reinterpret_cast<bf16_t*>(p.ws + OFF_WPAT)), nt * 64, kt * 64, false, tile); }
+    else if (it < 1728) { int i = it - 1600; int nt = i >> 3, kt = i & 7; tconv_tile(p.w_pb + (size_t)l * 512 * 1024, 1024, 512, (reinterpret_cast<bf16_t*>(p.ws + OFF_WPBT)), nt * 64, kt * 64, false, tile); }
+    else { int i = it - 1728; int nt = i >> 4, kt = i & 15; tconv_tile(p.w_out + (size_t)l * 1024 * 1024, 1024, 1024, (reinterpret_cast<bf16_t*>(p.ws + OFF_WOUTT)), nt * 64, kt * 64, false, tile); }
   }
   const int gtid = blockIdx.x * NTHREADS + otid(), gn = G * NTHREADS;
 #pragma unroll 4
   for (int idx = gtid; idx < 8 * 1024 * 512; idx += gn) {
     int b = idx >> 19, rem = idx & ((1 << 19) - 1);
-    p.KAs[(size_t)b * LS * 512 + rem] = f2bf(p.c_sb_k[(size_t)l * 8 * 1024 * 512 + idx]);
+    (reinterpret_cast<bf16_t*>(p.ws + OFF_KAS))[(size_t)b * LS * 512 + rem] = f2bf(p.c_sb_k[(size_t)l * 8 * 1024 * 512 + idx]);
   }
 #pragma unroll 4
   for (int idx = gtid; idx < 8 * 512 * 1024; idx += gn) {
     int b = idx >> 19, hd = (idx >> 10) & 511, t = idx & 1023;
-    p.VATs[((size_t)b * 512 + hd) * LS + t] = f2bf(p.c_sb_v[(((size_t)l * 8 + b) * 1024 + t) * 512 + hd]);
+    (reinterpret_cast<bf16_t*>(p.ws + OFF_VATS))[((size_t)b * 512 + hd) * LS + t] = f2bf(p.c_sb_v[(((size_t)l * 8 + b) * 1024 + t) * 512 + hd]);
   }
   for (int idx = gtid; idx < 8 * 1024 * 64; idx += gn) {
     int b = idx >> 16, rem = idx & 65535;
-    p.KBs[(size_t)b * LS * 64 + rem] = f2bf(p.c_dsa_k[(size_t)l * 8 * 65536 + idx]);
-    p.KIs[(size_t)b * LS * 64 + rem] = f2bf(p.c_idx_k[(size_t)l * 8 * 65536 + idx]);
+    (reinterpret_cast<bf16_t*>(p.ws + OFF_KBS))[(size_t)b * LS * 64 + rem] = f2bf(p.c_dsa_k[(size_t)l * 8 * 65536 + idx]);
+    (reinterpret_cast<bf16_t*>(p.ws + OFF_KIS))[(size_t)b * LS * 64 + rem] = f2bf(p.c_idx_k[(size_t)l * 8 * 65536 + idx]);
     int d = (idx >> 10) & 63, t = idx & 1023;
-    p.VBTs[((size_t)b * 64 + d) * LS + t] = f2bf(p.c_dsa_v[(((size_t)l * 8 + b) * 1024 + t) * 64 + d]);
+    (reinterpret_cast<bf16_t*>(p.ws + OFF_VBTS))[((size_t)b * 64 + d) * LS + t] = f2bf(p.c_dsa_v[(((size_t)l * 8 + b) * 1024 + t) * 64 + d]);
   }
 }
 
 DI void phase_prologue(const Params& p, char* smem) {
   const int tid = otid(), lane = tid & 63;
-  if (blockIdx.x == 0 && tid < 16) p.ctr[tid] = 0;
+  if (blockIdx.x == 0 && tid < 16) (reinterpret_cast<int*>(p.ws + OFF_CTR))[tid] = 0;
   for (int i = blockIdx.x * NTHREADS + tid; i < 4096; i += gridDim.x * NTHREADS) {
     int rel = i - 2047; int n = rel < 0 ? -rel : rel;
     float nf = (float)(n > 1 ? n : 1);
     int large = 8 + (int)(logf(nf / 8.f) / 2.7725887f * 8.f);
     large = large < 15 ? large : 15;
     int bk = (rel > 0 ? 16 : 0) + (n < 8 ? n : large);
-    p.btab[i] = (unsigned char)bk;
-  }
-  for (int row = blockIdx.x * NWAVES + (tid >> 6); row < MT; row += gridDim.x * NWAVES) {
-    const float* src = row < MP ? p.x_prompt + (size_t)row * 1024 : p.x_sample + (size_t)(row - MP) * 1024;
-    ln_row_wave(src, p.ln_in_g, p.ln_in_b, p.out + (size_t)row * 1024, p.Xb + (size_t)row * 1024, lane);
+    (reinterpret_cast<unsigned char*>(p.ws + OFF_BTAB))[i] = (unsigned char)bk;
+  }
+  {
+    const int stride = gridDim.x * NWAVES;
+    for (int row = blockIdx.x * NWAVES + (tid >> 6); row < MT; row += 2 * stride) {
+      const int row2 = row + stride;
+      const float* src = row < MP ? p.x_prompt + (size_t)row * 1024 : p.x_sample + (size_t)(row - MP) * 1024;
+      if (row2 < MT) {
+        const float* src2 = row2 < MP ? p.x_prompt + (size_t)row2 * 1024 : p.x_sample + (size_t)(row2 - MP) * 1024;
+        ln_rows2(src, src2, p.ln_in_g, p.ln_in_b, p.out + (size_t)row * 1024, (reinterpret_cast<bf16_t*>(p.ws + OFF_XB)) + (size_t)row * 1024, p.out + (size_t)row2 * 1024, (reinterpret_cast<bf16_t*>(p.ws + OFF_XB)) + (size_t)row2 * 1024, lane);
+      } else ln_row_wave(src, p.ln_in_g, p.ln_in_b, p.out + (size_t)row * 1024, (reinterpret_cast<bf16_t*>(p.ws + OFF_XB)) + (size_t)row * 1024, lane);
+    }
   }
   convert_layer(p, 0, smem);
 }
@@ -300,46 +357,17 @@
 
 DI bf16x4 pack4v(const f32x4 v) { return pack4(v[0], v[1], v[2], v[3]); }
 
-constexpr size_t al256(size_t x) { return (x + 255) & ~(size_t)255; }
-constexpr size_t OFF_XB = 0;
-constexpr size_t OFF_QA = OFF_XB + al256((size_t)MT * 1024 * 2);
-constexpr size_t OFF_GA = OFF_QA + al256((size_t)MT * 512 * 2);
-constexpr size_t OFF_GB = OFF_GA + al256((size_t)MT * 512 * 2);
-constexpr size_t OFF_QB = OFF_GB + al256((size_t)MT * 512 * 2);
-constexpr size_t OFF_QI = OFF_QB + al256((size_t)MT * 512 * 2);
-constexpr size_t OFF_KAP = OFF_QI + al256((size_t)MT * 512 * 2);
-constexpr size_t OFF_VATP = OFF_KAP + al256((size_t)MP * 512 * 2);
-constexpr size_t OFF_KAS = OFF_VATP + al256((size_t)MP * 512 * 2);
-constexpr size_t OFF_VATS = OFF_KAS + al256((size_t)8 * LS * 512 * 2);
-constexpr size_t OFF_KBP = OFF_VATS + al256((size_t)8 * LS * 512 * 2);
-constexpr size_t OFF_VBTP = OFF_KBP + al256((size_t)MP * 64 * 2);
-constexpr size_t OFF_KIP = OFF_VBTP + al256((size_t)MP * 64 * 2);
-constexpr size_t OFF_KBS = OFF_KIP + al256((size_t)MP * 64 * 2);
-constexpr size_t OFF_VBTS = OFF_KBS + al256((size_t)8 * LS * 64 * 2);
-constexpr size_t OFF_KIS = OFF_VBTS + al256((size_t)8 * LS * 64 * 2);
-constexpr size_t OFF_WI = OFF_KIS + al256((size_t)8 * LS * 64 * 2);
-constexpr size_t OFF_RA = OFF_WI + al256((size_t)MT * 8 * 4);
-constexpr size_t OFF_RB = OFF_RA + al256((size_t)MT * 1024 * 2);
-
 struct EpiProj {
-  static constexpr bool PERM = false, AFTER_DRAIN = false;
-  const Params& p; int layer;
+  static constexpr bool PERM = true, AFTER_DRAIN = false;
+  const Params& p; int layer; const __attribute__((address_space(3))) float* biasl;
   template <int GRP>
   DI void run(const f32x4 (&acc)[2][2][4][2], const pg8::Unit& u, int wr, int wc, int fr, int fq) const {
     constexpr int T = GRP ? LS : SEQ;
-    const float* bin = p.b_in + (size_t)layer * D_IN;
-    char* ws = reinterpret_cast<char*>(p.Xb);
+    char* ws = p.ws;
 #pragma unroll
     for (int bj = 0; bj < 2; ++bj) {
       const int nt = 2 * u.pn + bj;
-      f32x4 bias[2];
-#pragma unroll
-      for (int n = 0; n < 2; ++n) {
-        const int np = nt * 128 + 32 * wc + 16 * n + 4 * fq;
-        bias[n] = f32x4{0.f, 0.f, 0.f, 0.f};
-        if (np < 3784) bias[n] = *reinterpret_cast<const f32x4*>(bin + np);
-        else if (np >= 3840) bias[n] = *reinterpret_cast<const f32x4*>(bin + np - 56);
-      }
+      const __attribute__((address_space(3))) f32x4* bp = reinterpret_cast<const __attribute__((address_space(3))) f32x4*>(biasl + nt * 128 + 32 * wc + 8 * fq);
       const bool simple = (nt < 4) || (nt >= 12 && nt < 20) || (nt >= 21 && nt < 29) || (nt >= 30);
       if (simple) {
         size_t off; int ld, c0, act;
@@ -350,23 +378,24 @@
         else if (nt < 29) { off = OFF_QI; ld = 512; c0 = (nt - 25) * 128; act = 0; }
         else if (nt < 38) { off = OFF_RA; ld = 1024; c0 = (nt - 30) * 128; act = 2; }
         else { off = OFF_RB; ld = 1024; c0 = (nt - 38) * 128; act = 2; }
-        bf16_t* dst = reinterpret_cast<bf16_t*>(ws + off) + c0 + 32 * wc + 4 * fq;
+        bf16_t* dst = reinterpret_cast<bf16_t*>(ws + off) + c0 + 32 * wc + 8 * fq;
 #pragma unroll
         for (int ai = 0; ai < 2; ++ai)
 #pragma unroll
           for (int m = 0; m < 4; ++m) {
             int row = u.pm * 256 + 128 * ai + 64 * wr + 16 * m + fr;
             asm volatile("" : "+v"(row));
-            bf16_t* rp = dst + (size_t)row * ld;
+            u32x4v pk;
 #pragma unroll
             for (int n = 0; n < 2; ++n) {
-              f32x4 v = acc[ai][bj][m][n] + bias[n];
+              f32x4 v = acc[ai][bj][m][n] + bp[n];
               if (act != 0) {
 #pragma unroll
                 for (int j = 0; j < 4; ++j) { const float sg = sigmoidf_(v[j]); v[j] = (act == 1) ? v[j] * sg : sg; }
               }
-              st4(rp + 16 * n, pack4v(v));
+              if (n == 0) { pk.x = pk2(v[0], v[1]); pk.y = pk2(v[2], v[3]); } else { pk.z = pk2(v[0], v[1]); pk.w = pk2(v[2], v[3]); }
             }
+            *reinterpret_cast<u32x4v*>(dst + (size_t)row * ld) = pk;
           }
       } else {
 #pragma unroll
@@ -380,35 +409,35 @@
             const size_t orow = GRP ? (size_t)layer * MS + (row - MP) : (size_t)layer * MP + row;
 #pragma unroll
             for (int n = 0; n < 2; ++n) {
-              int ct = 32 * wc + 16 * n + 4 * fq;
+              int ct = 32 * wc + 8 * fq + 4 * n;
               asm volatile("" : "+v"(ct));
-              const f32x4 v = acc[ai][bj][m][n] + bias[n];
+              const f32x4 v = acc[ai][bj][m][n] + bp[n];
               if (nt < 8) {
                 const int c = (nt - 4) * 128 + ct;
                 *reinterpret_cast<f32x4*>(p.out + (GRP ? O_KAS : O_KAP) + orow * 512 + c) = v;
-                bf16_t* kd = GRP ? p.KAs + ((size_t)bb * LS + tt) * 512 + c : p.KAp + (size_t)row * 512 + c;
+                bf16_t* kd = GRP ? (reinterpret_cast<bf16_t*>(p.ws + OFF_KAS)) + ((size_t)bb * LS + tt) * 512 + c : (reinterpret_cast<bf16_t*>(p.ws + OFF_KAP)) + (size_t)row * 512 + c;
                 st4(kd, pack4v(v));
               } else if (nt < 12) {
                 const int c = (nt - 8) * 128 + ct;
                 *reinterpret_cast<f32x4*>(p.out + (GRP ? O_VAS : O_VAP) + orow * 512 + c) = v;
-                bf16_t* vd = (GRP ? p.VATs : p.VATp) + ((size_t)bb * 512 + c) * T + tt;
+                bf16_t* vd = (GRP ? (reinterpret_cast<bf16_t*>(p.ws + OFF_VATS)) : (reinterpret_cast<bf16_t*>(p.ws + OFF_VATP))) + ((size_t)bb * 512 + c) * T + tt;
                 vd[0] = f2bf(v[0]); vd[T] = f2bf(v[1]); vd[2 * T] = f2bf(v[2]); vd[3 * T] = f2bf(v[3]);
               } else if (nt == 20) {
                 if (wc < 2) {
                   *reinterpret_cast<f32x4*>(p.out + (GRP ? O_KBS : O_KBP) + orow * 64 + ct) = v;
-                  st4((GRP ? p.KBs : p.KBp) + ((size_t)bb * T + tt) * 64 + ct, pack4v(v));
+                  st4((GRP ? (reinterpret_cast<bf16_t*>(p.ws + OFF_KBS)) : (reinterpret_cast<bf16_t*>(p.ws + OFF_KBP))) + ((size_t)bb * T + tt) * 64 + ct, pack4v(v));
                 } else {
                   const int c = ct - 64;
                   *reinterpret_cast<f32x4*>(p.out + (GRP ? O_VBS : O_VBP) + orow * 64 + c) = v;
-                  bf16_t* vd = (GRP ? p.VBTs : p.VBTp) + ((size_t)bb * 64 + c) * T + tt;
+                  bf16_t* vd = (GRP ? (reinterpret_cast<bf16_t*>(p.ws + OFF_VBTS)) : (reinterpret_cast<bf16_t*>(p.ws + OFF_VBTP))) + ((size_t)bb * 64 + c) * T + tt;
                   vd[0] = f2bf(v[0]); vd[T] = f2bf(v[1]); vd[2 * T] = f2bf(v[2]); vd[3 * T] = f2bf(v[3]);
                 }
               } else {
                 if (wc < 2) {
                   *reinterpret_cast<f32x4*>(p.out + (GRP ? O_KIS : O_KIP) + orow * 64 + ct) = v;
-                  st4((GRP ? p.KIs : p.KIp) + ((size_t)bb * T + tt) * 64 + ct, pack4v(v));
+                  st4((GRP ? (reinterpret_cast<bf16_t*>(p.ws + OFF_KIS)) : (reinterpret_cast<bf16_t*>(p.ws + OFF_KIP))) + ((size_t)bb * T + tt) * 64 + ct, pack4v(v));
                 } else if (ct < 72) {
-                  *reinterpret_cast<f32x4*>(p.WI + (size_t)row * 8 + (ct - 64)) = v;
+                  *reinterpret_cast<f32x4*>((reinterpret_cast<float*>(p.ws + OFF_WI)) + (size_t)row * 8 + (ct - 64)) = v;
                 }
               }
             }
@@ -426,7 +455,7 @@
   static constexpr bool PERM = false, AFTER_DRAIN = false;
   const Params& p;
   DI void operator()(const f32x4 (&acc)[2][2][4][2], const pg8::Unit& u, int wr, int wc, int fr, int fq) const {
-    bf16_t* MERGED = p.GA;
+    bf16_t* MERGED = (reinterpret_cast<bf16_t*>(p.ws + OFF_GA));
 #pragma unroll
     for (int ai = 0; ai < 2; ++ai)
 #pragma unroll
@@ -439,10 +468,10 @@
             const size_t idx = (size_t)row * 1024 + u.pn * 256 + 128 * bj + 32 * wc + 16 * n + 4 * fq;
             const f32x4 a = acc[ai][bj][m][n];
             if (MODE == 0) {
-              const bf16x4 g = ld4(p.RA + idx);
+              const bf16x4 g = ld4((reinterpret_cast<bf16_t*>(p.ws + OFF_RA)) + idx);
               st4(MERGED + idx, pack4(bf2f(g[0]) * a[0], bf2f(g[1]) * a[1], bf2f(g[2]) * a[2], bf2f(g[3]) * a[3]));
             } else if (MODE == 1) {
-              const bf16x4 g = ld4(p.RB + idx); const bf16x4 o = ld4(MERGED + idx);
+              const bf16x4 g = ld4((reinterpret_cast<bf16_t*>(p.ws + OFF_RB)) + idx); const bf16x4 o = ld4(MERGED + idx);
               st4(MERGED + idx, pack4(bf2f(o[0]) + bf2f(g[0]) * a[0], bf2f(o[1]) + bf2f(g[1]) * a[1], bf2f(o[2]) + bf2f(g[2]) * a[2], bf2f(o[3]) + bf2f(g[3]) * a[3]));
             } else {
               f32x4 x = *reinterpret_cast<const f32x4*>(p.out + idx);
@@ -455,26 +484,32 @@
 };
 
 DI void phase_proj(const Params& p, int layer, char* smem) {
-  pg8::Gemm g{p.Xb, p.WinT, MT, D_INP, 1024};
-  pg8::StaticOrder S; S.init(MT, D_INP, gridDim.x, blockIdx.x);
-  EpiProj E{p, layer};
+  {
+    const float* bin = p.b_in + (size_t)layer * D_IN;
+    float* bl = reinterpret_cast<float*>(smem + 131072);
+    for (int i = otid(); i < D_INP; i += NTHREADS) bl[i] = (i < 3784) ? bin[i] : (i < 3840 ? 0.f : bin[i - 56]);
+    __syncthreads();
+  }
+  pg8::Gemm g{(reinterpret_cast<bf16_t*>(p.ws + OFF_XB)), (reinterpret_cast<bf16_t*>(p.ws + OFF_WINT)), MT, D_INP, 1024};
+  pg8::StaticOrder S; S.init(MT, D_INP, osg(gridDim.x), osg(blockIdx.x));
+  EpiProj E{p, layer, (const __attribute__((address_space(3))) float*)(smem + 131072)};
   pg8::gemm_phase<EpiProj, pg8::StaticOrder>((PG8_LAS unsigned char*)smem, g, S, E);
 }
 DI void phase_merge_a(const Params& p, char* smem) {
-  pg8::Gemm g{p.QA, p.WpaT, MT, 1024, 512};
-  pg8::StaticOrder S; S.init(MT, 1024, gridDim.x, blockIdx.x);
+  pg8::Gemm g{(reinterpret_cast<bf16_t*>(p.ws + OFF_QA)), (reinterpret_cast<bf16_t*>(p.ws + OFF_WPAT)), MT, 1024, 512};
+  pg8::StaticOrder S; S.init(MT, 1024, osg(gridDim.x), osg(blockIdx.x));
   EpiTail<0> E{p};
   pg8::gemm_phase<EpiTail<0>, pg8::StaticOrder>((PG8_LAS unsigned char*)smem, g, S, E);
 }
 DI void phase_merge_b(const Params& p, char* smem) {
-  pg8::Gemm g{p.QB, p.WpbT, MT, 1024, 512};
-  pg8::StaticOrder S; S.init(MT, 1024, gridDim.x, blockIdx.x);
+  pg8::Gemm g{(reinterpret_cast<bf16_t*>(p.ws + OFF_QB)), (reinterpret_cast<bf16_t*>(p.ws + OFF_WPBT)), MT, 1024, 512};
+  pg8::StaticOrder S; S.init(MT, 1024, osg(gridDim.x), osg(blockIdx.x));
   EpiTail<1> E{p};
   pg8::gemm_phase<EpiTail<1>, pg8::StaticOrder>((PG8_LAS unsigned char*)smem, g, S, E);
 }
 DI void phase_out(const Params& p, char* smem) {
-  pg8::Gemm g{p.GA, p.WoutT, MT, 1024, 1024};
-  pg8::StaticOrder S; S.init(MT, 1024, gridDim.x, blockIdx.x);
+  pg8::Gemm g{(reinterpret_cast<bf16_t*>(p.ws + OFF_GA)), (reinterpret_cast<bf16_t*>(p.ws + OFF_WOUTT)), MT, 1024, 1024};
+  pg8::StaticOrder S; S.init(MT, 1024, osg(gridDim.x), osg(blockIdx.x));
   EpiTail<2> E{p};
   pg8::gemm_phase<EpiTail<2>, pg8::StaticOrder>((PG8_LAS unsigned char*)smem, g, S, E);
 }
@@ -485,9 +520,9 @@
   const int T = grp ? LS : SEQ;
   const int qpos0 = grp ? PAST + t0 : t0;
   const int m0 = grp ? MP + b * DEC_SEQ + t0 : b * SEQ + t0;
-  const bf16_t* Kb = (grp ? p.KAs : p.KAp) + (size_t)b * T * 512 + h * 64;
-  const bf16_t* VTb = (grp ? p.VATs : p.VATp) + (size_t)(b * 8 + h) * 64 * T;
-  const bf16_t* qp = p.QA + (size_t)(m0 + c) * 512 + h * 64 + q4 * 8;
+  const bf16_t* Kb = (grp ? (reinterpret_cast<bf16_t*>(p.ws + OFF_KAS)) : (reinterpret_cast<bf16_t*>(p.ws + OFF_KAP))) + (size_t)b * T * 512 + h * 64;
+  const bf16_t* VTb = (grp ? (reinterpret_cast<bf16_t*>(p.ws + OFF_VATS)) : (reinterpret_cast<bf16_t*>(p.ws + OFF_VATP))) + (size_t)(b * 8 + h) * 64 * T;
+  const bf16_t* qp = (reinterpret_cast<bf16_t*>(p.ws + OFF_QA)) + (size_t)(m0 + c) * 512 + h * 64 + q4 * 8;
   const bf16x8 qf0 = ld8(qp), qf1 = ld8(qp + 32);
   const int qpos = qpos0 + c;
   float R = 0.f;
@@ -562,25 +597,24 @@
 #pragma unroll
   for (int dt = 0; dt < 4; ++dt) {
     const size_t off = (size_t)(m0 + c) * 512 + h * 64 + dt * 16 + 4 * q4;
-    const bf16x4 g = ld4(p.GA + off);
-    st4(p.QA + off, pack4(O[dt][0] * bf2f(g[0]), O[dt][1] * bf2f(g[1]), O[dt][2] * bf2f(g[2]), O[dt][3] * bf2f(g[3])));
+    const bf16x4 g = ld4((reinterpret_cast<bf16_t*>(p.ws + OFF_GA)) + off);
+    st4((reinterpret_cast<bf16_t*>(p.ws + OFF_QA)) + off, pack4(O[dt][0] * bf2f(g[0]), O[dt][1] * bf2f(g[1]), O[dt][2] * bf2f(g[2]), O[dt][3] * bf2f(g[3])));
   }
 }
 
 template <int NK>
-DI void topk_round(const float* Sh, int n_adm, int half, int l32, unsigned* bmrow) {
+DI void topk_round(const unsigned short* Sh, int n_adm, int half, int l32, unsigned* bmrow) {
   unsigned key[NK];
 #pragma unroll
   for (int i = 0; i < NK; ++i) {
     const int s = 32 * i + l32;
-    const unsigned u = __float_as_uint(Sh[s]);
-    const unsigned k = (u & 0x80000000u) ? ~u : (u | 0x80000000u);
+    const unsigned k = Sh[s];
     key[i] = (s < n_adm) ? k : 0u;
   }
   unsigned tau = 1u; int need = 0; bool done = true;
   if (n_adm > 256) {
     tau = 0u; done = false;
-    for (int bit = 31; bit >= 0; --bit) {
+    for (int bit = 15; bit >= 0; --bit) {
       const unsigned cand = tau | (1u << bit);
       int cnt = 0;
 #pragma unroll
@@ -626,7 +660,6 @@
 template <int grp>
 DI void dsa_item(const Params& p, int b, int tile32, char* smem) {
   const int tid = otid(), w = tid >> 6, lane = tid & 63, c = lane & 15, q4 = lane >> 4, half = lane >> 5, l32 = lane & 31;
-  float* S = reinterpret_cast<float*>(smem) + w * 4096;
   unsigned* bm = reinterpret_cast<unsigned*>(smem + LDS_BM);
   const unsigned char* btab = reinterpret_cast<const unsigned char*>(smem + LDS_BTAB);
   const float* rb = reinterpret_cast<const float*>(smem + LDS_RB);
@@ -635,53 +668,59 @@
   const int qpos0 = grp ? PAST + t0 : t0;
   const int m0 = grp ? MP + b * DEC_SEQ + t0 : b * SEQ + t0;
   const int n_adm = grp ? LS : ((qpos0 >> 6) + 1) * 64;
-  const bf16_t* KIb = (grp ? p.KIs : p.KIp) + (size_t)b * T * 64;
-  const bf16_t* KBb = (grp ? p.KBs : p.KBp) + (size_t)b * T * 64;
-  const bf16_t* VBTb = (grp ? p.VBTs : p.VBTp) + (size_t)b * 64 * T;
-
+  const bf16_t* KIb = (grp ? (reinterpret_cast<bf16_t*>(p.ws + OFF_KIS)) : (reinterpret_cast<bf16_t*>(p.ws + OFF_KIP))) + (size_t)b * T * 64;
+  const bf16_t* KBb = (grp ? (reinterpret_cast<bf16_t*>(p.ws + OFF_KBS)) : (reinterpret_cast<bf16_t*>(p.ws + OFF_KBP))) + (size_t)b * T * 64;
+  const bf16_t* VBTb = (grp ? (reinterpret_cast<bf16_t*>(p.ws + OFF_VBTS)) : (reinterpret_cast<bf16_t*>(p.ws + OFF_VBTP))) + (size_t)b * 64 * T;
+
+  unsigned short* S16 = reinterpret_cast<unsigned short*>(smem) + w * 8192;
+  {
+    const int tlA = c >> 3, hA = c & 7, tlC = q4 >> 1;
+    bf16x8 af[2][2]; float4 wv[2];
+#pragma unroll
+    for (int pr = 0; pr < 2; ++pr) {
+      const bf16_t* qip = (reinterpret_cast<bf16_t*>(p.ws + OFF_QI)) + (size_t)(m0 + 4 * w + 2 * pr + tlA) * 512 + hA * 64 + q4 * 8;
+      af[pr][0] = ld8(qip); af[pr][1] = ld8(qip + 32);
+      wv[pr] = *reinterpret_cast<const float4*>((reinterpret_cast<float*>(p.ws + OFF_WI)) + (size_t)(m0 + 4 * w + 2 * pr + tlC) * 8 + 4 * (q4 & 1));
+    }
+    const int nch = n_adm >> 6;
+    char* kis = smem + LDS_KI;
+    const int lrow = tid >> 3, lseg = tid & 7;
+    bf16x8 pre = ld8(KIb + (size_t)lrow * 64 + lseg * 8);
+    *reinterpret_cast<bf16x8*>(kis + lrow * 144 + lseg * 16) = pre;
+    __syncthreads();
+    for (int ch = 0; ch < nch; ++ch) {
+      const bool more = ch + 1 < nch;
+      if (more) pre = ld8(KIb + (size_t)((ch + 1) * 64 + lrow) * 64 + lseg * 8);
+      const char* cur = kis + (ch & 1) * 9216;
+#pragma unroll
+      for (int u = 0; u < 4; ++u) {
+        const char* rp = cur + (u * 16 + c) * 144 + q4 * 16;
+        const bf16x8 b0 = *reinterpret_cast<const bf16x8*>(rp), b1 = *reinterpret_cast<const bf16x8*>(rp + 64);
+#pragma unroll
+        for (int pr = 0; pr < 2; ++pr) {
+          f32x4 C = mfma16(af[pr][0], b0, f32x4{0.f, 0.f, 0.f, 0.f});
+          C = mfma16(af[pr][1], b1, C);
+          const float part = wv[pr].x * fmaxf(C[0], 0.f) + wv[pr].y * fmaxf(C[1], 0.f) + wv[pr].z * fmaxf(C[2], 0.f) + wv[pr].w * fmaxf(C[3], 0.f);
+          const F2 ps = swap16(part); const float full = ps.lo + ps.hi;
+          const unsigned hu = (unsigned)__builtin_bit_cast(unsigned short, (_Float16)full);
+          const unsigned hk = (hu & 0x8000u) ? (~hu & 0xFFFFu) : (hu | 0x8000u);
+          if ((q4 & 1) == 0) S16[(2 * pr + tlC) * 2048 + (ch * 4 + u) * 16 + c] = (unsigned short)hk;
+        }
+      }
+      if (more) *reinterpret_cast<bf16x8*>(kis + ((ch + 1) & 1) * 9216 + lrow * 144 + lseg * 16) = pre;
+      __syncthreads();
+    }
+  }
   for (int rnd = 0; rnd < 2; ++rnd) {
-    const int qa = 4 * w + 2 * rnd;
-    {
-      const int tlA = c >> 3, hA = c & 7;
-      const bf16_t* qip = p.QI + (size_t)(m0 + qa + tlA) * 512 + hA * 64 + q4 * 8;
-      const bf16x8 af0 = ld8(qip), af1 = ld8(qip + 32);
-      const int tlC = q4 >> 1;
-      const float4 wv = *reinterpret_cast<const float4*>(p.WI + (size_t)(m0 + qa + tlC) * 8 + 4 * (q4 & 1));
-      const int nch = n_adm >> 6;
-      char* kis = smem + LDS_KI;
-      const int lrow = tid >> 3, lseg = tid & 7;
-      bf16x8 pre = ld8(KIb + (size_t)lrow * 64 + lseg * 8);
-      *reinterpret_cast<bf16x8*>(kis + lrow * 144 + lseg * 16) = pre;
-      __syncthreads();
-      for (int ch = 0; ch < nch; ++ch) {
-        const bool more = ch + 1 < nch;
-        if (more) pre = ld8(KIb + (size_t)((ch + 1) * 64 + lrow) * 64 + lseg * 8);
-        const char* cur = kis + (ch & 1) * 9216;
-#pragma unroll
-        for (int u = 0; u < 4; ++u) {
-          const char* rp = cur + (u * 16 + c) * 144 + q4 * 16;
-          const bf16x8 b0 = *reinterpret_cast<const bf16x8*>(rp), b1 = *reinterpret_cast<const bf16x8*>(rp + 64);
-          f32x4 C = mfma16(af0, b0, f32x4{0.f, 0.f, 0.f, 0.f});
-          C = mfma16(af1, b1, C);
-          const float part = wv.x * fmaxf(C[0], 0.f) + wv.y * fmaxf(C[1], 0.f) + wv.z * fmaxf(C[2], 0.f) + wv.w * fmaxf(C[3], 0.f);
-          const F2 pr = swap16(part); const float full = pr.lo + pr.hi;
-          if ((q4 & 1) == 0) S[tlC * 2048 + (ch * 4 + u) * 16 + c] = full;
-        }
-        if (more) *reinterpret_cast<bf16x8*>(kis + ((ch + 1) & 1) * 9216 + lrow * 144 + lseg * 16) = pre;
-        __syncthreads();
-      }
-    }
-    {
-      const float* Sh = S + half * 2048;
-      unsigned* bmrow = bm + (qa + half) * 64;
-      const int nreg = n_adm >> 5;
-      if (nreg <= 16) topk_round<16>(Sh, n_adm, half, l32, bmrow);
-      else if (nreg <= 32) topk_round<32>(Sh, n_adm, half, l32, bmrow);
-      else if (nreg <= 48) topk_round<48>(Sh, n_adm, half, l32, bmrow);
-      else topk_round<64>(Sh, n_adm, half, l32, bmrow);
-    }
-    __syncthreads();
-  }
+    const unsigned short* Sh = S16 + (2 * rnd + half) * 2048;
+    unsigned* bmrow = bm + (4 * w + 2 * rnd + half) * 64;
+    const int nreg = n_adm >> 5;
+    if (nreg <= 16) topk_round<16>(Sh, n_adm, half, l32, bmrow);
+    else if (nreg <= 32) topk_round<32>(Sh, n_adm, half, l32, bmrow);
+    else if (nreg <= 48) topk_round<48>(Sh, n_adm, half, l32, bmrow);
+    else topk_round<64>(Sh, n_adm, half, l32, bmrow);
+  }
+  __syncthreads();
 
   {
     const int tl = c >> 3, h = c & 7;
@@ -689,7 +728,7 @@
 #pragma unroll
     for (int ct = 0; ct < 2; ++ct) {
       qloc[ct] = 4 * w + 2 * ct + tl; qrow[ct] = m0 + qloc[ct]; qposc[ct] = qpos0 + qloc[ct];
-      const bf16_t* qp = p.QB + (size_t)qrow[ct] * 512 + h * 64 + q4 * 8;
+      const bf16_t* qp = (reinterpret_cast<bf16_t*>(p.ws + OFF_QB)) + (size_t)qrow[ct] * 512 + h * 64 + q4 * 8;
       qf[ct][0] = ld8(qp); qf[ct][1] = ld8(qp + 32);
     }
     f32x4 O[2][4]; float mrun[2] = {-1e30f, -1e30f}, lrun[2] = {0.f, 0.f};
@@ -773,8 +812,8 @@
 #pragma unroll
       for (int dt = 0; dt < 4; ++dt) {
         const size_t off = (size_t)qrow[ct] * 512 + h * 64 + dt * 16 + 4 * q4;
-        const bf16x4 g = ld4(p.GB + off);
-        st4(p.QB + off, pack4(O[ct][dt][0] * inv * bf2f(g[0]), O[ct][dt][1] * inv * bf2f(g[1]), O[ct][dt][2] * inv * bf2f(g[2]), O[ct][dt][3] * inv * bf2f(g[3])));
+        const bf16x4 g = ld4((reinterpret_cast<bf16_t*>(p.ws + OFF_GB)) + off);
+        st4((reinterpret_cast<bf16_t*>(p.ws + OFF_QB)) + off, pack4(O[ct][dt][0] * inv * bf2f(g[0]), O[ct][dt][1] * inv * bf2f(g[1]), O[ct][dt][2] * inv * bf2f(g[2]), O[ct][dt][3] * inv * bf2f(g[3])));
       }
     }
   }
@@ -783,18 +822,18 @@
 
 DI void phase_attn(const Params& p, int layer, char* smem) {
   const int tid = otid();
-  for (int i = tid; i < 4096; i += NTHREADS) smem[LDS_BTAB + i] = (char)p.btab[i];
+  for (int i = tid; i < 4096; i += NTHREADS) smem[LDS_BTAB + i] = (char)(reinterpret_cast<unsigned char*>(p.ws + OFF_BTAB))[i];
   if (tid < 256) reinterpret_cast<float*>(smem + LDS_RB)[tid] = p.rel_bias[tid];
   __syncthreads();
   int* slot = reinterpret_cast<int*>(smem + LDS_SLOT);
   const int w = tid >> 6;
   const int total = 16 + 2048 + 32 + 4096;
-  if (tid == 0) *slot = atomicAdd(&p.ctr[layer], 1);
+  if (tid == 0) *slot = atomicAdd(&(reinterpret_cast<int*>(p.ws + OFF_CTR))[layer], 1);
   __syncthreads();
   int item = *slot;
   while (item < total) {
     int nxt = 0;
-    if (tid == 0) nxt = atomicAdd(&p.ctr[layer], 1);
+    if (tid == 0) nxt = atomicAdd(&(reinterpret_cast<int*>(p.ws + OFF_CTR))[layer], 1);
     if (item < 16) dsa_item<1>(p, item >> 1, item & 1, smem);
     else if (item < 2064) { const int i = item - 16; dsa_item<0>(p, i >> 6, 63 - (i & 63), smem); }
     else if (item < 2096) { const int i = item - 2064; sb_item<1>(p, i >> 2, 2 * (i & 3) + (w >> 2), (w & 3) * 16); }
@@ -808,8 +847,15 @@
 
 DI void phase_ln(const Params& p, int layer, char* smem) {
   const int tid = otid(), lane = tid & 63;
-  for (int row = blockIdx.x * NWAVES + (tid >> 6); row < MT; row += gridDim.x * NWAVES)
-    ln_row_wave(p.out + (size_t)row * 1024, p.ln_g + layer * 1024, p.ln_b + layer * 1024, p.out + (size_t)row * 1024, p.Xb + (size_t)row * 1024, lane);
+  {
+    const int stride = gridDim.x * NWAVES;
+    const float* g = p.ln_g + layer * 1024; const float* b = p.ln_b + layer * 1024;
+    for (int row = blockIdx.x * NWAVES + (tid >> 6); row < MT; row += 2 * stride) {
+      const int row2 = row + stride;
+      if (row2 < MT) ln_rows2(p.out + (size_t)row * 1024, p.out + (size_t)row2 * 1024, g, b, p.out + (size_t)row * 1024, (reinterpret_cast<bf16_t*>(p.ws + OFF_XB)) + (size_t)row * 1024, p.out + (size_t)row2 * 1024, (reinterpret_cast<bf16_t*>(p.ws + OFF_XB)) + (size_t)row2 * 1024, lane);
+      else ln_row_wave(p.out + (size_t)row * 1024, g, b, p.out + (size_t)row * 1024, (reinterpret_cast<bf16_t*>(p.ws + OFF_XB)) + (size_t)row * 1024, lane);
+    }
+  }
   if (layer + 1 < DEPTH) convert_layer(p, layer + 1, smem);
 }
 
@@ -818,7 +864,7 @@
   cg::grid_group grid = cg::this_grid();
   phase_prologue(p, smem);
   grid.sync();
-  unsigned* bar = reinterpret_cast<unsigned*>(p.ctr + 8);
+  unsigned* bar = reinterpret_cast<unsigned*>((reinterpret_cast<int*>(p.ws + OFF_CTR)) + 8);
   unsigned nb = 0; const unsigned G = gridDim.x;
 #pragma nounroll
   for (int l = 0; l < DEPTH; ++l) {
@@ -827,7 +873,6 @@
     phase_attn(p, l, smem);
     gbar(bar, ++nb * G);
     phase_merge_a(p, smem);
-    gbar(bar, ++nb * G);
     phase_merge_b(p, smem);
     gbar(bar, ++nb * G);
     phase_out(p, smem);
@@ -876,36 +921,8 @@
   p.w_pa = (const float*)d_in[11]; p.w_pb = (const float*)d_in[12]; p.w_out = (const float*)d_in[13]; p.ln_g = (const float*)d_in[14]; p.ln_b = (const float*)d_in[15];
   p.rel_bias = (const float*)d_in[16];
   p.out = (float*)d_out;
-  char* ws = (char*)d_ws; size_t off = 0;
-  auto take = [&](size_t bytes) { char* r = ws + off; off += (bytes + 255) & ~(size_t)255; return r; };
-  p.Xb = (bf16_t*)take((size_t)MT * 1024 * 2);
-  p.QA = (bf16_t*)take((size_t)MT * 512 * 2);
-  p.GA = (bf16_t*)take((size_t)MT * 512 * 2);
-  p.GB = (bf16_t*)take((size_t)MT * 512 * 2);
-  p.QB = (bf16_t*)take((size_t)MT * 512 * 2);
-  p.QI = (bf16_t*)take((size_t)MT * 512 * 2);
-  p.KAp = (bf16_t*)take((size_t)MP * 512 * 2);
-  p.VATp = (bf16_t*)take((size_t)MP * 512 * 2);
-  p.KAs = (bf16_t*)take((size_t)8 * LS * 512 * 2);
-  p.VATs = (bf16_t*)take((size_t)8 * LS * 512 * 2);
-  p.KBp = (bf16_t*)take((size_t)MP * 64 * 2);
-  p.VBTp = (bf16_t*)take((size_t)MP * 64 * 2);
-  p.KIp = (bf16_t*)take((size_t)MP * 64 * 2);
-  p.KBs = (bf16_t*)take((size_t)8 * LS * 64 * 2);
-  p.VBTs = (bf16_t*)take((size_t)8 * LS * 64 * 2);
-  p.KIs = (bf16_t*)take((size_t)8 * LS * 64 * 2);
-  p.WI = (float*)take((size_t)MT * 8 * 4);
-  p.RA = (bf16_t*)take((size_t)MT * 1024 * 2);
-  p.RB = (bf16_t*)take((size_t)MT * 1024 * 2);
-  p.WinT = (bf16_t*)take((size_t)D_INP * 1024 * 2);
-  p.WpaT = (bf16_t*)take((size_t)1024 * 512 * 2);
-  p.WpbT = (bf16_t*)take((size_t)1024 * 512 * 2);
-  p.WoutT = (bf16_t*)take((size_t)1024 * 1024 * 2);
-  p.btab = (unsigned char*)take(4096);
-  p.ctr = (int*)take(256);
-  if ((size_t)((char*)p.QA - ws) != OFF_QA || (size_t)((char*)p.GA - ws) != OFF_GA || (size_t)((char*)p.GB - ws) != OFF_GB || (size_t)((char*)p.QB - ws) != OFF_QB ||
-      (size_t)((char*)p.QI - ws) != OFF_QI || (size_t)((char*)p.RA - ws) != OFF_RA || (size_t)((char*)p.RB - ws) != OFF_RB) { fprintf(stderr, "kernel_launch: workspace offset mismatch\n"); return; }
-  if (off > ws_size) { fprintf(stderr, "kernel_launch: workspace too small: need %zu have %zu\n", off, ws_size); return; }
+  p.ws = (char*)d_ws;
+  if (OFF_END > ws_size) { fprintf(stderr, "kernel_launch: workspace too small: need %zu have %zu\n", (size_t)OFF_END, ws_size); return; }
 #if USE_COOP
   void* args[] = {&p};
   hipError_t e = hipLaunchCooperativeKernel((const void*)mega_kernel, dim3(grid_blocks), dim3(NTHREADS), args, LDS_BYTES, stream);
```

Result: faster. 11.39 ms (-6.4%).
